# Optimization experiments

Hardware: AMD Instinct MI355X
Metric: run time of the kernel (lower is better)

Reference implementation:

```python
"""Hybrid decoder layer (Hymba-style parallel head groups) with DeepNorm post-normalisation.

Per layer i (post-norm, alpha = (2*DEPTH)**0.25):
  h <- LN_a(alpha*h + 0.5*SwiGLU_1(h))                 macaron half-step FFN
  u  = h @ W_in                                         single combined projection, columns split by head group
  att = MoBA block-sparse causal attention (16 heads) with shared T5 relative-position bias
  rw  = RWKV-7 time mixing (16 heads, 64x64 matrix state per head)
  h <- LN_b(alpha*h + concat(att, rw) @ W_out)
  h <- LN_c(alpha*h + 0.5*SwiGLU_2(h))                 macaron half-step FFN
  h <- LN_d(alpha*h + sigmoid(h @ W_g + b_g) * (p[i] @ W_p))   per-layer input embedding

Inputs: x (BATCH, SEQ, D_MODEL), p (DEPTH, BATCH, SEQ, 256), per-layer parameters stacked on a
leading DEPTH axis, one relative-bias table (32, 16) shared by all layers.
Output: (BATCH, SEQ, D_MODEL).
"""
import math
import jax
import jax.numpy as jnp
from jax import lax

D_MODEL = 2048
BATCH = 2
SEQ = 4096
DEPTH = 1

HEAD_DIM = 64
ATT_HEADS = 16
RWKV_HEADS = 16
ATT_WIDTH = ATT_HEADS * HEAD_DIM
RWKV_WIDTH = RWKV_HEADS * HEAD_DIM
MIX_WIDTH = ATT_WIDTH + RWKV_WIDTH
MOBA_BLOCK = 256
MOBA_TOPK = 3
Q_CHUNK = 128
REL_BUCKETS = 32
REL_MAX_DIST = 128
DECAY_LORA = 64
AAA_LORA = 64
GATE_LORA = 160
RWKV_COLS = 3 * RWKV_WIDTH + DECAY_LORA + AAA_LORA + GATE_LORA
IN_COLS = 3 * ATT_WIDTH + RWKV_COLS
D_FF = 5632
PLE_DIM = 256
LN_EPS = 1e-5
GN_EPS = 64e-5
NEG = -1e30
DEEPNORM_ALPHA = (2 * DEPTH) ** 0.25
DEEPNORM_BETA = (8 * DEPTH) ** -0.25


def layer_norm(x, g, b):
    xf = x.astype(jnp.float32)
    mu = xf.mean(-1, keepdims=True)
    var = jnp.square(xf - mu).mean(-1, keepdims=True)
    return (xf - mu) * lax.rsqrt(var + LN_EPS) * g + b


def swiglu(x, w_gate, w_up, w_down):
    return (jax.nn.silu(x @ w_gate) * (x @ w_up)) @ w_down


def rel_bucket(dist):
    max_exact = REL_BUCKETS // 2
    n = jnp.maximum(dist, 0)
    nf = jnp.maximum(n, 1).astype(jnp.float32)
    large = max_exact + (jnp.log(nf / max_exact) / math.log(REL_MAX_DIST / max_exact)
                         * (REL_BUCKETS - max_exact)).astype(jnp.int32)
    large = jnp.minimum(large, REL_BUCKETS - 1)
    return jnp.where(n < max_exact, n, large)


def moba_attention(q, k, v, rel_bias):
    B, H, S, Dh = q.shape
    nb = -(-S // MOBA_BLOCK)
    pad = nb * MOBA_BLOCK - S
    kp = jnp.pad(k, ((0, 0), (0, 0), (0, pad), (0, 0)))
    vp = jnp.pad(v, ((0, 0), (0, 0), (0, pad), (0, 0)))
    k_blk = kp.reshape(B, H, nb, MOBA_BLOCK, Dh)
    v_blk = vp.reshape(B, H, nb, MOBA_BLOCK, Dh)
    k_mean = k_blk.mean(axis=3)
    topk = min(MOBA_TOPK, nb)
    bias_hb = rel_bias.T.astype(jnp.float32)
    head_idx = jnp.arange(H)[None, :, None, None, None]
    offs = jnp.arange(MOBA_BLOCK)
    scale = Dh ** -0.5
    gather = jax.vmap(jax.vmap(lambda blocks, idx: blocks[idx]))

    def chunk(c):
        q0 = c * Q_CHUNK
        qc = lax.dynamic_slice_in_dim(q, q0, Q_CHUNK, axis=2)
        q_pos = q0 + jnp.arange(Q_CHUNK)
        own = q0 // MOBA_BLOCK
        gate = jnp.einsum('bhqd,bhnd->bhqn', qc, k_mean)
        gate = jnp.where(jnp.arange(nb) < own, gate, -jnp.inf)
        _, sel = lax.top_k(gate, topk)
        sel_ok = jnp.arange(topk) < own
        ks = gather(k_blk, sel)
        vs = gather(v_blk, sel)
        s_sel = jnp.einsum('bhqd,bhqnld->bhqnl', qc, ks) * scale
        k_pos_sel = sel[..., None] * MOBA_BLOCK + offs
        b_sel = bias_hb[head_idx, rel_bucket(q_pos[None, None, :, None, None] - k_pos_sel)]
        s_sel = jnp.where(sel_ok[:, None], s_sel + b_sel, NEG)
        k_own = lax.dynamic_slice_in_dim(kp, own * MOBA_BLOCK, MOBA_BLOCK, axis=2)
        v_own = lax.dynamic_slice_in_dim(vp, own * MOBA_BLOCK, MOBA_BLOCK, axis=2)
        dist_own = q_pos[:, None] - (own * MOBA_BLOCK + offs)[None, :]
        s_own = jnp.einsum('bhqd,bhld->bhql', qc, k_own) * scale
        s_own = jnp.where(dist_own >= 0, s_own + bias_hb[:, rel_bucket(dist_own)], NEG)
        n_sel = topk * MOBA_BLOCK
        logits = jnp.concatenate([s_sel.reshape(B, H, Q_CHUNK, n_sel), s_own], axis=-1)
        probs = jax.nn.softmax(logits, axis=-1)
        p_sel = probs[..., :n_sel].reshape(B, H, Q_CHUNK, topk, MOBA_BLOCK)
        p_own = probs[..., n_sel:]
        return (jnp.einsum('bhqnl,bhqnld->bhqd', p_sel, vs)
                + jnp.einsum('bhql,bhld->bhqd', p_own, v_own))

    outs = lax.map(chunk, jnp.arange(S // Q_CHUNK))
    return outs.transpose(1, 2, 0, 3, 4).reshape(B, H, S, Dh)


def rwkv7_time_mix(u, shift_mix, w0, w2, a0, a2, g2, k_k, k_a, r_k, gn_g, gn_b):
    u = u.astype(jnp.float32)
    B, S, _ = u.shape
    H, N, C = RWKV_HEADS, HEAD_DIM, RWKV_WIDTH
    prev = jnp.pad(u, ((0, 0), (1, 0), (0, 0)))[:, :-1]
    u = u + (prev - u) * shift_mix
    r = u[..., 0:C]
    k = u[..., C:2 * C]
    v = u[..., 2 * C:3 * C]
    wd = u[..., 3 * C:3 * C + DECAY_LORA]
    ad = u[..., 3 * C + DECAY_LORA:3 * C + DECAY_LORA + AAA_LORA]
    gd = u[..., 3 * C + DECAY_LORA + AAA_LORA:]
    w_log = -jax.nn.softplus(-(w0 + jnp.tanh(wd) @ w2)) - 0.5
    decay = jnp.exp(-jnp.exp(w_log))
    a = jax.nn.sigmoid(a0 + ad @ a2)
    g = jax.nn.sigmoid(gd) @ g2
    kk = (k * k_k).reshape(B, S, H, N)
    kk = kk / jnp.maximum(jnp.linalg.norm(kk, axis=-1, keepdims=True), 1e-12)
    k = k * (1.0 + (a - 1.0) * k_a)
    hd = lambda t: t.reshape(B, S, H, N)
    r_h, k_h, v_h, w_h, a_h = hd(r), hd(k), hd(v), hd(decay), hd(a)

    def step(state, inp):
        r_t, w_t, k_t, v_t, aa_t, bb_t = inp
        sa = jnp.einsum('bhij,bhj->bhi', state, aa_t)
        state = (state * w_t[:, :, None, :] + sa[..., None] * bb_t[:, :, None, :]
                 + v_t[..., None] * k_t[:, :, None, :])
        return state, jnp.einsum('bhij,bhj->bhi', state, r_t)

    xs = tuple(t.transpose(1, 0, 2, 3) for t in (r_h, w_h, k_h, v_h, -kk, kk * a_h))
    _, ys = lax.scan(step, jnp.zeros((B, H, N, N), jnp.float32), xs)
    y = ys.transpose(1, 0, 2, 3)
    mu = y.mean(-1, keepdims=True)
    var = jnp.square(y - mu).mean(-1, keepdims=True)
    y = ((y - mu) * lax.rsqrt(var + GN_EPS)).reshape(B, S, C) * gn_g + gn_b
    bonus = (r_h * k_h * r_k).sum(-1, keepdims=True) * v_h
    return (y + bonus.reshape(B, S, C)) * g


def setup_inputs(seed: int = 0) -> dict:
    key = jax.random.key(seed)
    ks = iter(jax.random.split(key, 40))
    nrm = lambda shape, s: jax.random.normal(next(ks), shape, jnp.float32) * s
    gain = lambda shape: 1.0 + nrm(shape, 0.02)
    L = DEPTH
    col_scale = jnp.concatenate([
        jnp.ones((2 * ATT_WIDTH,), jnp.float32),
        jnp.full((ATT_WIDTH,), DEEPNORM_BETA, jnp.float32),
        jnp.ones((2 * RWKV_WIDTH,), jnp.float32),
        jnp.full((RWKV_WIDTH,), DEEPNORM_BETA, jnp.float32),
        jnp.ones((DECAY_LORA + AAA_LORA + GATE_LORA,), jnp.float32)])
    return {
        "x": nrm((BATCH, SEQ, D_MODEL), 1.0),
        "p": nrm((DEPTH, BATCH, SEQ, PLE_DIM), 1.0),
        "ffn1_w_gate": nrm((L, D_MODEL, D_FF), D_MODEL ** -0.5),
        "ffn1_w_up": nrm((L, D_MODEL, D_FF), D_MODEL ** -0.5),
        "ffn1_w_down": nrm((L, D_FF, D_MODEL), DEEPNORM_BETA * D_FF ** -0.5),
        "ln1_g": gain((L, D_MODEL)),
        "ln1_b": nrm((L, D_MODEL), 0.02),
        "w_in": nrm((L, D_MODEL, IN_COLS), D_MODEL ** -0.5) * col_scale,
        "rel_bias": nrm((REL_BUCKETS, ATT_HEADS), 0.5),
        "shift_mix": jax.random.uniform(next(ks), (L, RWKV_COLS), jnp.float32),
        "decay_w0": jax.random.uniform(next(ks), (L, RWKV_WIDTH), jnp.float32, -6.0, 1.0),
        "decay_w2": nrm((L, DECAY_LORA, RWKV_WIDTH), 0.5 * DECAY_LORA ** -0.5),
        "a_a0": nrm((L, RWKV_WIDTH), 0.1),
        "a_a2": nrm((L, AAA_LORA, RWKV_WIDTH), 0.5 * AAA_LORA ** -0.5),
        "gate_g2": nrm((L, GATE_LORA, RWKV_WIDTH), GATE_LORA ** -0.5),
        "k_k": 0.85 + nrm((L, RWKV_WIDTH), 0.05),
        "k_a": 1.0 + nrm((L, RWKV_WIDTH), 0.05),
        "r_k": nrm((L, RWKV_HEADS, HEAD_DIM), 0.1),
        "gn_g": gain((L, RWKV_WIDTH)),
        "gn_b": nrm((L, RWKV_WIDTH), 0.02),
        "w_out": nrm((L, MIX_WIDTH, D_MODEL), DEEPNORM_BETA * MIX_WIDTH ** -0.5),
        "ln2_g": gain((L, D_MODEL)),
        "ln2_b": nrm((L, D_MODEL), 0.02),
        "ffn2_w_gate": nrm((L, D_MODEL, D_FF), D_MODEL ** -0.5),
        "ffn2_w_up": nrm((L, D_MODEL, D_FF), D_MODEL ** -0.5),
        "ffn2_w_down": nrm((L, D_FF, D_MODEL), DEEPNORM_BETA * D_FF ** -0.5),
        "ln3_g": gain((L, D_MODEL)),
        "ln3_b": nrm((L, D_MODEL), 0.02),
        "ple_w_up": nrm((L, PLE_DIM, D_MODEL), DEEPNORM_BETA * PLE_DIM ** -0.5),
        "ple_w_gate": nrm((L, D_MODEL, D_MODEL), D_MODEL ** -0.5),
        "ple_b_gate": nrm((L, D_MODEL), 0.02),
        "ln4_g": gain((L, D_MODEL)),
        "ln4_b": nrm((L, D_MODEL), 0.02),
    }


def reference(x, p, ffn1_w_gate, ffn1_w_up, ffn1_w_down, ln1_g, ln1_b, w_in, rel_bias,
              shift_mix, decay_w0, decay_w2, a_a0, a_a2, gate_g2, k_k, k_a, r_k, gn_g, gn_b,
              w_out, ln2_g, ln2_b, ffn2_w_gate, ffn2_w_up, ffn2_w_down, ln3_g, ln3_b,
              ple_w_up, ple_w_gate, ple_b_gate, ln4_g, ln4_b):
    B, S, _ = x.shape
    h = x.astype(jnp.float32)
    alpha = DEEPNORM_ALPHA
    for i in range(DEPTH):
        h = layer_norm(alpha * h + 0.5 * swiglu(h, ffn1_w_gate[i], ffn1_w_up[i], ffn1_w_down[i]),
                       ln1_g[i], ln1_b[i])
        u = (h @ w_in[i]).astype(jnp.float32)
        heads = lambda t: t.reshape(B, S, ATT_HEADS, HEAD_DIM).transpose(0, 2, 1, 3)
        q = heads(u[..., 0:ATT_WIDTH])
        k = heads(u[..., ATT_WIDTH:2 * ATT_WIDTH])
        v = heads(u[..., 2 * ATT_WIDTH:3 * ATT_WIDTH])
        att = moba_attention(q, k, v, rel_bias)
        att = att.transpose(0, 2, 1, 3).reshape(B, S, ATT_WIDTH)
        rw = rwkv7_time_mix(u[..., 3 * ATT_WIDTH:], shift_mix[i], decay_w0[i], decay_w2[i],
                            a_a0[i], a_a2[i], gate_g2[i], k_k[i], k_a[i], r_k[i], gn_g[i], gn_b[i])
        mix = jnp.concatenate([att, rw], axis=-1) @ w_out[i]
        h = layer_norm(alpha * h + mix, ln2_g[i], ln2_b[i])
        h = layer_norm(alpha * h + 0.5 * swiglu(h, ffn2_w_gate[i], ffn2_w_up[i], ffn2_w_down[i]),
                       ln3_g[i], ln3_b[i])
        e = p[i].astype(jnp.float32) @ ple_w_up[i]
        gate = jax.nn.sigmoid(h @ ple_w_gate[i] + ple_b_gate[i])
        h = layer_norm(alpha * h + gate * e, ln4_g[i], ln4_b[i])
    return h.astype(x.dtype)
```

## Files before the change

kernel.hip:

```cpp
#include <hip/hip_runtime.h>
#include <cstdio>
#include <cstdint>
namespace pg8 {
#define PG8_LAS __attribute__((address_space(3)))
typedef unsigned short bf16_t;
typedef short bf16x8 __attribute__((ext_vector_type(8)));
typedef float f32x4 __attribute__((ext_vector_type(4)));
typedef unsigned u32x4 __attribute__((ext_vector_type(4)));
constexpr int BM = 256, BK = 64, HALF = 128, HTB = HALF * BK * 2  , STAGE_BYTES = 8 * HTB, NXCD = 8, WGM = 8;

__host__ __device__ __forceinline__ int lds_byte(int r, int c) { const int st = (r >> 4) * 2 + (c >> 5), rr = r & 15, cc = c & 31, ob = rr * 64 + cc * 2; return st * 1024 + (ob ^ (((ob >> 9) & 1) << 5)); }
__host__ __device__ __forceinline__ void stage_rc(int b, int& R, int& C) { const int st = b / 1024, sb = b % 1024, swz = sb ^ (((sb >> 9) & 1) << 5); R = (st >> 1) * 16 + swz / 64; C = (st & 1) * 32 + (swz % 64) / 2; }
__host__ __device__ __forceinline__ int perm32(int rho) { const int n = rho >> 4, i = rho & 15; return 8 * (i >> 2) + 4 * n + (i & 3); }

struct Unit { int pm, pn; };
struct Gemm { const bf16_t* A; const bf16_t* Bt; int M, N, K; };

struct StaticOrder {
    int nM, nN, nwg, G, c;
    __host__ __device__ void init(int M, int N, int G_, int c_) { nM = M / BM; nN = N / BM; nwg = nM * nN; G = G_; c = c_; }
    __host__ __device__ bool next(int i, Unit& u) const {
        const long L = (long)i * G + c; if (L >= nwg) return false;
        int wgid = (int)L; { const int q = nwg / NXCD, r = nwg % NXCD, xcd = wgid % NXCD, off = wgid / NXCD; wgid = (xcd < r ? xcd * (q + 1) : r * (q + 1) + (xcd - r) * q) + off; }
        const int nig = WGM * nN, gid = wgid / nig, fm = gid * WGM, gsz = (nM - fm) < WGM ? (nM - fm) : WGM;
        u.pm = fm + ((wgid % nig) % gsz); u.pn = (wgid % nig) / gsz; return true;
    }
    __device__ __forceinline__ void a_ready(const Unit&) const {}
    __device__ __forceinline__ void done(const Unit&) const {}
};

__device__ __forceinline__ unsigned cvt_pk_bf16(float lo, float hi) { unsigned r; asm volatile("v_cvt_pk_bf16_f32 %0, %1, %2" : "=v"(r) : "v"(lo), "v"(hi)); return r; }
typedef float f32x2 __attribute__((ext_vector_type(2)));
__device__ __forceinline__ f32x2 gelu_pk(f32x2 v) {
    const f32x2 av = __builtin_elementwise_abs(v), d = av * 0.2316418882f + 1.0f;
    f32x2 t; t.x = __builtin_amdgcn_rcpf(d.x); t.y = __builtin_amdgcn_rcpf(d.y);
    f32x2 q = t * 0.5307027145f + (-0.7265760135f); q = q * t + 0.7107068705f; q = q * t + (-0.142248368f); q = q * t + 0.127414796f; q = q * t;
    const f32x2 s = (v * v) * (-0.72134752044f);
    f32x2 e; e.x = __builtin_amdgcn_exp2f(s.x); e.y = __builtin_amdgcn_exp2f(s.y);
    const f32x2 m = v * (q * e), r = v - m;
    f32x2 o; o.x = v.x < 0.f ? m.x : r.x; o.y = v.y < 0.f ? m.y : r.y; return o;
}

template <int ACT  > struct EpiBf16 {
    static constexpr bool PERM = true, AFTER_DRAIN = false; static_assert(ACT == 0 || ACT == 1, "EpiBf16: ACT is 0 (none) or 1 (gelu_pk)");
    bf16_t* O; int ldc; const float* bias; int split_cols; size_t split_stride; float scale0;
    __device__ __forceinline__ void operator()(const f32x4 (&acc)[2][2][4][2], const Unit& u, int wr, int wc, int fr, int fq) const {
        const int row0 = u.pm * BM + wr * 64 + fr; int colt = u.pn * BM; bf16_t* base = O;
        float sc = 1.f; if (split_cols) { const int t = colt / split_cols; base += (size_t)t * split_stride; colt -= t * split_cols; if (t == 0) sc = scale0; }
        const int col0 = colt + wc * 32 + 8 * fq, bcol0 = u.pn * BM + wc * 32 + 8 * fq;
        f32x4 bv[2][2];
#pragma unroll
        for (int bj = 0; bj < 2; ++bj)
#pragma unroll
            for (int n = 0; n < 2; ++n) bv[bj][n] = bias ? *(const f32x4*)(bias + bcol0 + bj * HALF + 4 * n) : (f32x4){0.f, 0.f, 0.f, 0.f};
#pragma unroll
        for (int ai = 0; ai < 2; ++ai)
#pragma unroll
            for (int m = 0; m < 4; ++m) { bf16_t* rowp = base + (size_t)(row0 + ai * HALF + m * 16) * ldc + col0;
#pragma unroll
                for (int bj = 0; bj < 2; ++bj) { f32x4 v0 = acc[ai][bj][m][0] + bv[bj][0], v1 = acc[ai][bj][m][1] + bv[bj][1];
                    if (ACT == 1) { f32x2 a = gelu_pk((f32x2){v0[0], v0[1]}), b = gelu_pk((f32x2){v0[2], v0[3]}), c = gelu_pk((f32x2){v1[0], v1[1]}), d = gelu_pk((f32x2){v1[2], v1[3]});
                        v0 = (f32x4){a.x, a.y, b.x, b.y}; v1 = (f32x4){c.x, c.y, d.x, d.y}; }
                    v0 = v0 * sc; v1 = v1 * sc; u32x4 w; w.x = cvt_pk_bf16(v0[0], v0[1]); w.y = cvt_pk_bf16(v0[2], v0[3]); w.z = cvt_pk_bf16(v1[0], v1[1]); w.w = cvt_pk_bf16(v1[2], v1[3]);
                    *(u32x4*)(rowp + bj * HALF) = w; } }
    }
};
__device__ __forceinline__ float sigmoid_f(float x) { return __builtin_amdgcn_rcpf(1.0f + __builtin_amdgcn_exp2f(-1.4426950408889634f * x)); }
struct EpiSwiGLU {
    static constexpr bool PERM = true, AFTER_DRAIN = false;
    bf16_t* O; int ldc;
    __device__ __forceinline__ void operator()(const f32x4 (&acc)[2][2][4][2], const Unit& u, int wr, int wc, int fr, int fq) const {
        const int row0 = u.pm * BM + wr * 64 + fr; const int col0 = u.pn * HALF + wc * 32 + 8 * fq;
#pragma unroll
        for (int ai = 0; ai < 2; ++ai)
#pragma unroll
            for (int m = 0; m < 4; ++m) { bf16_t* rowp = O + (size_t)(row0 + ai * HALF + m * 16) * ldc + col0;
                const f32x4 g0 = acc[ai][0][m][0], g1 = acc[ai][0][m][1], u0 = acc[ai][1][m][0], u1 = acc[ai][1][m][1];
                f32x4 h0, h1;
#pragma unroll
                for (int i = 0; i < 4; ++i) { h0[i] = g0[i] * sigmoid_f(g0[i]) * u0[i]; h1[i] = g1[i] * sigmoid_f(g1[i]) * u1[i]; }
                u32x4 w; w.x = cvt_pk_bf16(h0[0], h0[1]); w.y = cvt_pk_bf16(h0[2], h0[3]); w.z = cvt_pk_bf16(h1[0], h1[1]); w.w = cvt_pk_bf16(h1[2], h1[3]);
                *(u32x4*)rowp = w; }
    }
};
struct EpiResid {
    static constexpr bool PERM = false, AFTER_DRAIN = false;
    const float* base; float* out; int ldc; float alpha, s;
    __device__ __forceinline__ void operator()(const f32x4 (&acc)[2][2][4][2], const Unit& u, int wr, int wc, int fr, int fq) const {
        const int col0 = u.pn * BM + wc * 32 + 4 * fq;
#pragma unroll
        for (int ai = 0; ai < 2; ++ai)
#pragma unroll
            for (int m = 0; m < 4; ++m) { const size_t off = (size_t)(u.pm * BM + ai * HALF + wr * 64 + m * 16 + fr) * ldc + col0;
#pragma unroll
                for (int bj = 0; bj < 2; ++bj)
#pragma unroll
                    for (int n = 0; n < 2; ++n) { const f32x4 bs = *(const f32x4*)(base + off + bj * HALF + n * 16);
                        *(f32x4*)(out + off + bj * HALF + n * 16) = bs * alpha + acc[ai][bj][m][n] * s; }
                if (m & 1) asm volatile("" ::: "memory"); }
    }
};
struct EpiPle {
    static constexpr bool PERM = false, AFTER_DRAIN = false;
    const float* base; float* out; const bf16_t* e; const float* bias; int ldc; float alpha;
    __device__ __forceinline__ void operator()(const f32x4 (&acc)[2][2][4][2], const Unit& u, int wr, int wc, int fr, int fq) const {
        typedef unsigned u32x2v __attribute__((ext_vector_type(2)));
        const int col0 = u.pn * BM + wc * 32 + 4 * fq;
        f32x4 bv[2][2];
#pragma unroll
        for (int bj = 0; bj < 2; ++bj)
#pragma unroll
            for (int n = 0; n < 2; ++n) bv[bj][n] = *(const f32x4*)(bias + col0 + bj * HALF + n * 16);
#pragma unroll
        for (int ai = 0; ai < 2; ++ai)
#pragma unroll
            for (int m = 0; m < 4; ++m) { const size_t off = (size_t)(u.pm * BM + ai * HALF + wr * 64 + m * 16 + fr) * ldc + col0;
#pragma unroll
                for (int bj = 0; bj < 2; ++bj)
#pragma unroll
                    for (int n = 0; n < 2; ++n) { const f32x4 bs = *(const f32x4*)(base + off + bj * HALF + n * 16);
                        const u32x2v ew = *(const u32x2v*)(e + off + bj * HALF + n * 16);
                        f32x4 ev; ev[0] = __uint_as_float(ew.x << 16); ev[1] = __uint_as_float(ew.x & 0xffff0000u); ev[2] = __uint_as_float(ew.y << 16); ev[3] = __uint_as_float(ew.y & 0xffff0000u);
                        const f32x4 a = acc[ai][bj][m][n] + bv[bj][n]; f32x4 o;
#pragma unroll
                        for (int i = 0; i < 4; ++i) o[i] = bs[i] * alpha + sigmoid_f(a[i]) * ev[i];
                        *(f32x4*)(out + off + bj * HALF + n * 16) = o; }
                if (m & 1) asm volatile("" ::: "memory"); }
    }
};
template <class Epi, class Sched, bool ALIGN_EPI = false, bool SP2 = false>
__device__ __forceinline__ void gemm_phase(PG8_LAS unsigned char* lds, const Gemm g, const Sched& S, const Epi& E) {
    const int tid = threadIdx.x, wid = __builtin_amdgcn_readfirstlane(tid >> 6), lane = tid & 63, wr = wid >> 2, wc = wid & 3, fr = lane & 15, fq = lane >> 4;
    const int K = g.K, nt = K / BK;
    unsigned voffA[2], voffB[2];
#pragma unroll
    for (int i = 0; i < 2; ++i) { int R, C; stage_rc(tid * 16 + i * 8192, R, C); const int Rb = Epi::PERM ? ((R & ~31) + perm32(R & 31)) : R;
        voffA[i] = (unsigned)(R * K + C) * 2u; voffB[i] = (unsigned)(Rb * K + C) * 2u; }
    const size_t kstep = (size_t)(BK * 2);
    const size_t hstep = (size_t)HALF * K * 2;
    const size_t tstep = 2 * hstep;
    const unsigned ldsw = (unsigned)wid * 1024u;
    const int aoff = lds_byte(wr * 64 + fr, fq * 8), boff = lds_byte(wc * 32 + fr, fq * 8);
#define PG8_SA(b, h) (((b) * 2 + (h)) * HTB)
#define PG8_SB(b, h) ((4 + (b) * 2 + (h)) * HTB)
#define PG8_STAGE(bufoff, gbase, voff) do { _Pragma("unroll") for (int _i = 0; _i < 2; ++_i) \
        __builtin_amdgcn_global_load_lds((const unsigned*)((const char*)(gbase) + (voff)[_i]), (PG8_LAS unsigned*)(lds + (bufoff) + ldsw + _i * 8192), 16, 0, 0); } while (0)
#define PG8_LDA(dst, b, h) do { _Pragma("unroll") for (int m = 0; m < 4; ++m) _Pragma("unroll") for (int k = 0; k < 2; ++k) dst[m][k] = *(const PG8_LAS bf16x8*)(lds + PG8_SA(b, h) + aoff + m * 2048 + k * 1024); } while (0)
#define PG8_LDB(dst, b, h) do { _Pragma("unroll") for (int n = 0; n < 2; ++n) _Pragma("unroll") for (int k = 0; k < 2; ++k) dst[n][k] = *(const PG8_LAS bf16x8*)(lds + PG8_SB(b, h) + boff + n * 2048 + k * 1024); } while (0)
#define PG8_MMA(ai, bj, At, Bt) do { __builtin_amdgcn_s_setprio(1); _Pragma("unroll") for (int m = 0; m < 4; ++m) _Pragma("unroll") for (int n = 0; n < 2; ++n) _Pragma("unroll") for (int k = 0; k < 2; ++k) \
        acc[ai][bj][m][n] = __builtin_amdgcn_mfma_f32_16x16x32_bf16(Bt[n][k], At[m][k], acc[ai][bj][m][n], 0, 0, 0); __builtin_amdgcn_s_setprio(0); } while (0)
#define PG8_WAIT_V(n) asm volatile("s_waitcnt vmcnt(" #n ")" ::: "memory")
#define PG8_WAIT_L(n) asm volatile("s_waitcnt lgkmcnt(" #n ")" ::: "memory")
#define PG8_BAR __builtin_amdgcn_s_barrier()
#define PG8_SCHED __builtin_amdgcn_sched_barrier(0)
    Unit cur, nxt; int ui = 0;
    if (!S.next(0, cur)) return;
    f32x4 acc[2][2][4][2];
#pragma unroll
    for (int a = 0; a < 2; ++a)
#pragma unroll
        for (int b = 0; b < 2; ++b)
#pragma unroll
            for (int m = 0; m < 4; ++m)
#pragma unroll
                for (int n = 0; n < 2; ++n) acc[a][b][m][n] = (f32x4){0.f, 0.f, 0.f, 0.f};
    bf16x8 At[4][2], B0[2][2], B1[2][2];
    const char* cA = (const char*)g.A + (size_t)cur.pm * tstep; const char* cB = (const char*)g.Bt + (size_t)cur.pn * tstep;
    S.a_ready(cur);
    if constexpr (SP2) {
        PG8_STAGE(PG8_SB(0, 0), cB, voffB); PG8_STAGE(PG8_SB(0, 1), cB + hstep, voffB); PG8_STAGE(PG8_SA(0, 0), cA, voffA); PG8_STAGE(PG8_SA(0, 1), cA + hstep, voffA);
        if (wr == 1) PG8_BAR;
        PG8_WAIT_V(2); PG8_BAR;
        PG8_STAGE(PG8_SB(1, 0), cB + kstep, voffB); PG8_STAGE(PG8_SA(1, 0), cA + kstep, voffA); PG8_STAGE(PG8_SB(1, 1), cB + hstep + kstep, voffB);
        PG8_WAIT_V(6); PG8_BAR;
    } else {
        PG8_STAGE(PG8_SB(0, 0), cB, voffB); PG8_STAGE(PG8_SA(0, 0), cA, voffA); PG8_STAGE(PG8_SB(0, 1), cB + hstep, voffB); PG8_STAGE(PG8_SA(0, 1), cA + hstep, voffA);
        if (wr == 1) PG8_BAR;
        PG8_WAIT_V(4); PG8_BAR;
        PG8_STAGE(PG8_SB(1, 0), cB + kstep, voffB); PG8_STAGE(PG8_SA(1, 0), cA + kstep, voffA); PG8_STAGE(PG8_SB(1, 1), cB + hstep + kstep, voffB);
        PG8_WAIT_V(6); PG8_BAR;
    }
    for (;;) {
        const bool has_next = S.next(ui + 1, nxt);
        const char* nA = has_next ? (const char*)g.A + (size_t)nxt.pm * tstep : cA; const char* nB = has_next ? (const char*)g.Bt + (size_t)nxt.pn * tstep : cB;
        for (int t = 0; t < nt; t += 2) {
            const bool last = (t == nt - 2);
            const char* a1 = cA + (size_t)(t + 1) * kstep;
            const char* a2 = last ? nA : cA + (size_t)(t + 2) * kstep; const char* b2 = last ? nB : cB + (size_t)(t + 2) * kstep;
            const char* a3 = a2 + kstep; const char* b3 = b2 + kstep;
            if (last && has_next) S.a_ready(nxt);
            if constexpr (SP2) {
            PG8_LDB(B0, 0, 0); PG8_LDB(B1, 0, 1); PG8_SCHED; PG8_LDA(At, 0, 0); PG8_STAGE(PG8_SA(1, 1), a1 + hstep, voffA);
            PG8_WAIT_V(8); PG8_WAIT_L(0); PG8_BAR; PG8_MMA(0, 0, At, B0); PG8_MMA(0, 1, At, B1); PG8_BAR; PG8_SCHED;
            PG8_LDA(At, 0, 1); PG8_STAGE(PG8_SB(0, 0), b2, voffB); PG8_STAGE(PG8_SB(0, 1), b2 + hstep, voffB); PG8_STAGE(PG8_SA(0, 0), a2, voffA);
            PG8_WAIT_V(8); PG8_WAIT_L(0); PG8_BAR; PG8_MMA(1, 0, At, B0); PG8_MMA(1, 1, At, B1); PG8_BAR; PG8_SCHED;
            PG8_LDB(B0, 1, 0); PG8_LDB(B1, 1, 1); PG8_SCHED; PG8_LDA(At, 1, 0); PG8_STAGE(PG8_SA(0, 1), a2 + hstep, voffA);
            PG8_WAIT_V(8); PG8_WAIT_L(0); PG8_BAR; PG8_MMA(0, 0, At, B0); PG8_MMA(0, 1, At, B1); PG8_BAR; PG8_SCHED;
            PG8_LDA(At, 1, 1); PG8_STAGE(PG8_SB(1, 0), b3, voffB); PG8_STAGE(PG8_SB(1, 1), b3 + hstep, voffB); PG8_STAGE(PG8_SA(1, 0), a3, voffA);
            PG8_WAIT_V(8); PG8_WAIT_L(0); PG8_BAR; PG8_MMA(1, 0, At, B0); PG8_MMA(1, 1, At, B1); PG8_BAR; PG8_SCHED;
            } else {
            PG8_LDB(B0, 0, 0); PG8_SCHED; PG8_LDA(At, 0, 0); PG8_STAGE(PG8_SA(1, 1), a1 + hstep, voffA);
            PG8_WAIT_L(8); PG8_BAR; PG8_WAIT_L(0); PG8_MMA(0, 0, At, B0); PG8_BAR; PG8_SCHED;
            PG8_LDB(B1, 0, 1); PG8_STAGE(PG8_SB(0, 0), b2, voffB);
            PG8_BAR; PG8_WAIT_L(0); PG8_MMA(0, 1, At, B1); PG8_BAR;
            PG8_LDA(At, 0, 1); PG8_STAGE(PG8_SA(0, 0), a2, voffA);
            PG8_BAR; PG8_WAIT_L(0); PG8_MMA(1, 0, At, B0); PG8_BAR; PG8_SCHED;
            PG8_STAGE(PG8_SB(0, 1), b2 + hstep, voffB);
            PG8_WAIT_V(6); PG8_BAR; PG8_MMA(1, 1, At, B1); PG8_BAR;
            PG8_LDB(B0, 1, 0); PG8_SCHED; PG8_LDA(At, 1, 0); PG8_STAGE(PG8_SA(0, 1), a2 + hstep, voffA);
            PG8_WAIT_L(8); PG8_BAR; PG8_WAIT_L(0); PG8_MMA(0, 0, At, B0); PG8_BAR; PG8_SCHED;
            PG8_LDB(B1, 1, 1); PG8_STAGE(PG8_SB(1, 0), b3, voffB);
            PG8_BAR; PG8_WAIT_L(0); PG8_MMA(0, 1, At, B1); PG8_BAR;
            PG8_LDA(At, 1, 1); PG8_STAGE(PG8_SA(1, 0), a3, voffA);
            PG8_BAR; PG8_WAIT_L(0); PG8_MMA(1, 0, At, B0); PG8_BAR; PG8_SCHED;
            PG8_STAGE(PG8_SB(1, 1), b3 + hstep, voffB);
            PG8_WAIT_V(6); PG8_BAR; PG8_MMA(1, 1, At, B1); PG8_BAR;
            }
        }
        if constexpr (ALIGN_EPI) { if (wr == 0) PG8_BAR; }
        if constexpr (!Epi::AFTER_DRAIN) { E(acc, cur, wr, wc, fr, fq); S.done(cur); }
        if (!has_next) break;
#pragma unroll
        for (int a = 0; a < 2; ++a)
#pragma unroll
            for (int b = 0; b < 2; ++b)
#pragma unroll
                for (int m = 0; m < 4; ++m)
#pragma unroll
                    for (int n = 0; n < 2; ++n) acc[a][b][m][n] = (f32x4){0.f, 0.f, 0.f, 0.f};
        cur = nxt; cA = nA; cB = nB; ++ui;
        if constexpr (ALIGN_EPI) { if (wr == 1) PG8_BAR; }
    }
    PG8_WAIT_V(0);
    if constexpr (!ALIGN_EPI) { if (wr == 0) PG8_BAR; }
    PG8_BAR;
    if constexpr (Epi::AFTER_DRAIN) { E.fused(acc, cur, wr, wc, fr, fq, lds, wid, lane); S.done(cur); }
#undef PG8_SA
#undef PG8_SB
#undef PG8_STAGE
#undef PG8_LDA
#undef PG8_LDB
#undef PG8_MMA
#undef PG8_WAIT_V
#undef PG8_WAIT_L
#undef PG8_BAR
#undef PG8_SCHED
}
}

constexpr int NWAVES = 8, NT = NWAVES * 64;
constexpr int BATCH = 2, SEQ = 4096, DM = 2048, M = BATCH * SEQ;
constexpr int DFF = 5632, NGU = 2 * DFF;
constexpr int INC = 6432, INP = 6656;
constexpr int AW = 1024, RW = 1024, NH = 16, HD = 64;
constexpr int PLE = 256;
constexpr int UQ = 0, UK = 1024, UV = 2048, UR = 3072;
constexpr float LN_EPS = 1e-5f, GN_EPS = 64e-5f;
constexpr float ALPHA = 1.189207115002721f;
constexpr float LOG2E = 1.4426950408889634f;

constexpr size_t MiB = 1u << 20;
constexpr size_t WS_CTL = 0, CTL_ZERO_BYTES = 1 * MiB;
constexpr size_t WS_WGU = 2 * MiB;
constexpr size_t WS_WD = 46 * MiB;
constexpr size_t WS_WIN = 68 * MiB;
constexpr size_t WS_WOUT = 94 * MiB;
constexpr size_t WS_WPG = 102 * MiB;
constexpr size_t WS_WPU = 110 * MiB;
constexpr size_t WS_SMALL = 111 * MiB;
constexpr size_t WS_XB = 112 * MiB;
constexpr size_t WS_BIG = 144 * MiB;
constexpr size_t WS_MIX = 248 * MiB;
constexpr size_t WS_SCAN = 280 * MiB;
constexpr size_t WS_PB = 392 * MiB;
constexpr size_t WS_END = 396 * MiB;
constexpr size_t SM_W2T = 0, SM_A2T = 131072, SM_G2T = 262144, SM_KMEAN = 655360;
constexpr size_t WS_BONUS = 1 * MiB;
static_assert(SM_G2T + 1024 * 192 * 2 <= SM_KMEAN && SM_KMEAN + 2 * 16 * 16 * 64 * 2 <= MiB, "small map");
constexpr int CW_TMO = 0, CW_BAR = 4096, CW_QUEUE = 8192;

constexpr int RING_BYTES = 131072;
constexpr int LDSCTL_OFF = RING_BYTES, MISC_OFF = LDSCTL_OFF + 320;
constexpr int LDS_BYTES = 147456;

#define GAS __attribute__((address_space(1)))
#define LAS __attribute__((address_space(3)))
typedef unsigned short bf16;
typedef unsigned v4u __attribute__((ext_vector_type(4)));
typedef unsigned v2u __attribute__((ext_vector_type(2)));
typedef float f32x4 __attribute__((ext_vector_type(4)));
typedef float f32x16 __attribute__((ext_vector_type(16)));
typedef short bf16x8 __attribute__((ext_vector_type(8)));
typedef short s16x4 __attribute__((ext_vector_type(4)));
typedef GAS unsigned gu32;
#define RLX_AGENT __ATOMIC_RELAXED, __HIP_MEMORY_SCOPE_AGENT
#define LDS_WAIT() asm volatile("s_waitcnt lgkmcnt(0)" ::: "memory")
#define VM_WAIT() asm volatile("s_waitcnt vmcnt(0)" ::: "memory")
__device__ __forceinline__ unsigned f2bf(float f) { unsigned u = __builtin_bit_cast(unsigned, f); return (u + 0x7fffu + ((u >> 16) & 1u)) >> 16; }
__device__ __forceinline__ unsigned pk2(float lo, float hi) { return f2bf(lo) | (f2bf(hi) << 16); }
__device__ __forceinline__ float bf2f(unsigned short b) { return __uint_as_float((unsigned)b << 16); }
__device__ __forceinline__ float bflo(unsigned w) { return __uint_as_float(w << 16); }
__device__ __forceinline__ float bfhi(unsigned w) { return __uint_as_float(w & 0xffff0000u); }

#define XB_TMO      128
#define XB_XCNT(j)  (256  + 64 * (j))
#define XB_XSUB(j)  (1280 + 64 * (j))
#define XB_XGEN(j)  (2304 + 64 * (j))
#define XB_TOP      3328
#define XB_TOPGEN   3392
#define XCD_BAR_WORDS 3456
#define XB_SPIN_CAP (1u << 18)
__device__ __forceinline__ unsigned xb_ld(unsigned* p)              { return __hip_atomic_load(p, __ATOMIC_RELAXED, __HIP_MEMORY_SCOPE_AGENT); }
__device__ __forceinline__ unsigned xb_add(unsigned* p, unsigned v) { return __hip_atomic_fetch_add(p, v, __ATOMIC_RELAXED, __HIP_MEMORY_SCOPE_AGENT); }
__device__ __forceinline__ unsigned xb_xcc_id() { return (unsigned)__builtin_amdgcn_s_getreg((3 << 11) | 20) & 0xFu; }
#define XB_SPIN(cond, bar) do { unsigned _sp = 0; while (cond) { __builtin_amdgcn_s_sleep(1); \
    if ((++_sp & 255u) == 0u) { if (xb_ld(&(bar)[XB_TMO])) break; if (_sp > XB_SPIN_CAP) { atomicAdd(&(bar)[XB_TMO], 1u); break; } } } } while (0)
struct XcdBarrier { unsigned* bar; unsigned x; volatile LAS unsigned* st; };
__device__ __forceinline__ XcdBarrier xcd_barrier_post(unsigned* bar, volatile LAS unsigned* st) {
    XcdBarrier b; b.bar = bar; b.x = xb_xcc_id(); b.st = st;
    if (threadIdx.x == 0) (void)xb_add(&bar[XB_XCNT(b.x)], 1u);
    return b;
}
__device__ __forceinline__ void xcd_barrier_complete(unsigned* bar, unsigned x, unsigned& nloc, unsigned& nx) {
    const unsigned G = gridDim.x * gridDim.y * gridDim.z;
    unsigned sum, cnt, mine, sp = 0u;
    for (;;) {
        sum = 0u; cnt = 0u; mine = 0u;
#pragma unroll
        for (unsigned j = 0; j < 16; ++j) { const unsigned c = xb_ld(&bar[XB_XCNT(j)]); sum += c; cnt += (c > 0u) ? 1u : 0u; mine = (j == x) ? c : mine; }
        if (sum == G) break;
        __builtin_amdgcn_s_sleep(1);
        if ((++sp & 255u) == 0u) { if (xb_ld(&bar[XB_TMO])) break; if (sp > XB_SPIN_CAP) { atomicAdd(&bar[XB_TMO], 1u); break; } }
    }
    nloc = mine > 0u ? mine : 1u; nx = cnt > 0u ? cnt : 1u;
}
__device__ __forceinline__ void xcd_barrier(const XcdBarrier& b) {
    asm volatile("s_waitcnt vmcnt(0)" ::: "memory");
    __syncthreads();
    if (threadIdx.x == 0) {
        unsigned* bar = b.bar;
        __builtin_amdgcn_s_waitcnt(0);
        unsigned nloc = b.st[0], nx = b.st[1];
        if (nloc == 0u) { xcd_barrier_complete(bar, b.x, nloc, nx); b.st[0] = nloc; b.st[1] = nx; }
        const unsigned old = xb_add(&bar[XB_XSUB(b.x)], 1u);
        const unsigned gen = old / nloc;
        if (old + 1u == (gen + 1u) * nloc) {
            __builtin_amdgcn_fence(__ATOMIC_RELEASE, "agent");
            asm volatile("s_waitcnt vmcnt(0)" ::: "memory");
            const unsigned og = xb_add(&bar[XB_TOP], 1u);
            const unsigned tg = og / nx;
            if (og + 1u == (tg + 1u) * nx) xb_add(&bar[XB_TOPGEN], 1u);
            else XB_SPIN(xb_ld(&bar[XB_TOPGEN]) == tg, bar);
            __builtin_amdgcn_fence(__ATOMIC_ACQUIRE, "agent");
            xb_add(&bar[XB_XGEN(b.x)], 1u);
            asm volatile("s_waitcnt vmcnt(0)" ::: "memory");
        } else {
            XB_SPIN(xb_ld(&bar[XB_XGEN(b.x)]) == gen, bar);
            __builtin_amdgcn_fence(__ATOMIC_ACQUIRE, "agent");
            asm volatile("s_waitcnt vmcnt(0)" ::: "memory");
        }
    }
    __syncthreads();
}

struct Args { const float* in[33]; float* out; unsigned char* ws; int ph_lo, ph_hi; };
struct Frame {
    LAS unsigned char* lds;
    int tid, lane, wave, G, bid;
    const float* const* in;
    float* hz;
    unsigned char* ws;
};
__device__ __forceinline__ float wave_sum(float v) {
#pragma unroll
    for (int o = 1; o < 64; o <<= 1) v += __shfl_xor(v, o);
    return v;
}

struct TrItem { f32x4 v[8]; };
__device__ __forceinline__ void tr_load(TrItem& T, const float* W, int Kvalid, int N, int k0, int n0, int lane) {
#pragma unroll
    for (int i = 0; i < 8; ++i) { const int kk = (lane >> 3) + 8 * i; T.v[i] = (f32x4){0.f, 0.f, 0.f, 0.f}; if (k0 + kk < Kvalid) T.v[i] = *(const GAS f32x4*)(W + (size_t)(k0 + kk) * N + n0 + 4 * (lane & 7)); }
}
__device__ __forceinline__ void tr_store(const TrItem& T, bf16* WT, int ldo, int orow0, LAS float* scr, int k0, int lane) {
#pragma unroll
    for (int i = 0; i < 8; ++i) { const int kk = (lane >> 3) + 8 * i; LAS float* d = scr + kk * 33 + 4 * (lane & 7); d[0] = T.v[i][0]; d[1] = T.v[i][1]; d[2] = T.v[i][2]; d[3] = T.v[i][3]; }
    LDS_WAIT(); asm volatile("" ::: "memory");
    const int c = lane & 7;
#pragma unroll
    for (int j = 0; j < 4; ++j) { const int n = (lane >> 3) + 8 * j; const LAS float* s = scr + (8 * c) * 33 + n;
        v4u o; o.x = pk2(s[0 * 33], s[1 * 33]); o.y = pk2(s[2 * 33], s[3 * 33]); o.z = pk2(s[4 * 33], s[5 * 33]); o.w = pk2(s[6 * 33], s[7 * 33]);
        *(GAS v4u*)(WT + (size_t)(orow0 + n) * ldo + k0 + 8 * c) = o; }
    LDS_WAIT(); asm volatile("" ::: "memory");
}
__device__ __forceinline__ void transpose_job(Frame& F, const float* W, int Kvalid, int Kpad, int N, bf16* WT, int ldo, int mode, int& base) {
    LAS float* scr = (LAS float*)(F.lds + F.wave * 16384);
    const int gw = F.bid * NWAVES + F.wave, NGW = F.G * NWAVES;
    const int nblk = N / 32, items = (Kpad / 64) * nblk;
    const int first = (gw - base % NGW + NGW) % NGW;
#define TR_DECODE(it, k0_, n0_, orow_) const int k0_ = 64 * ((it) / nblk), n0_ = 32 * ((it) % nblk), orow_ = (mode == 0) ? n0_ : ((n0_ >> 7) * 256 + (mode == 2 ? 128 : 0) + (n0_ & 127))
    TrItem A, B;
    int it = first;
    if (it < items) { TR_DECODE(it, k0, n0, orow); (void)orow; tr_load(A, W, Kvalid, N, k0, n0, F.lane); }
    while (it < items) {
        { const int nx = it + NGW; if (nx < items) { TR_DECODE(nx, k1, n1, orow1); (void)orow1; tr_load(B, W, Kvalid, N, k1, n1, F.lane); }
          TR_DECODE(it, k0, n0, orow); (void)n0; tr_store(A, WT, ldo, orow, scr, k0, F.lane); it = nx; }
        if (it >= items) break;
        { const int nx = it + NGW; if (nx < items) { TR_DECODE(nx, k1, n1, orow1); (void)orow1; tr_load(A, W, Kvalid, N, k1, n1, F.lane); }
          TR_DECODE(it, k0, n0, orow); (void)n0; tr_store(B, WT, ldo, orow, scr, k0, F.lane); it = nx; }
    }
#undef TR_DECODE
    base += items;
}
__device__ __forceinline__ void convert_bf16(Frame& F, const float* src, bf16* dst, size_t n) {
    const size_t gt = (size_t)F.bid * NT + F.tid, NGT = (size_t)F.G * NT, n8 = n / 8;
    for (size_t i = gt; i < n8; i += 4 * NGT) { f32x4 a[4], b[4];
#pragma unroll
        for (int u = 0; u < 4; ++u) if (i + u * NGT < n8) { a[u] = *(const GAS f32x4*)(src + (i + u * NGT) * 8); b[u] = *(const GAS f32x4*)(src + (i + u * NGT) * 8 + 4); }
#pragma unroll
        for (int u = 0; u < 4; ++u) if (i + u * NGT < n8) { v4u o; o.x = pk2(a[u][0], a[u][1]); o.y = pk2(a[u][2], a[u][3]); o.z = pk2(b[u][0], b[u][1]); o.w = pk2(b[u][2], b[u][3]); *(GAS v4u*)(dst + (i + u * NGT) * 8) = o; } }
}
__device__ __forceinline__ void ffn_weights(Frame& F, int gi, int ui, int di, int& base) {
    transpose_job(F, F.in[gi], DM, DM, DFF, (bf16*)(F.ws + WS_WGU), DM, 1, base);
    transpose_job(F, F.in[ui], DM, DM, DFF, (bf16*)(F.ws + WS_WGU), DM, 2, base);
    transpose_job(F, F.in[di], DFF, DFF, DM, (bf16*)(F.ws + WS_WD), DFF, 0, base);
}

template <bool WRITE_BF16>
__device__ __forceinline__ void ln_phase(Frame& F, float* hz, const float* g, const float* b, bf16* hb) {
    const int gw = F.bid * NWAVES + F.wave, NGW = F.G * NWAVES;
    f32x4 gv[8], bv[8];
#pragma unroll
    for (int j = 0; j < 8; ++j) { gv[j] = *(const GAS f32x4*)(g + F.lane * 4 + 256 * j); bv[j] = *(const GAS f32x4*)(b + F.lane * 4 + 256 * j); }
    for (int m = gw; m < M; m += NGW) {
        GAS f32x4* xr = (GAS f32x4*)(hz + (size_t)m * DM) + F.lane;
        f32x4 v[8]; float s = 0.f;
#pragma unroll
        for (int j = 0; j < 8; ++j) { v[j] = xr[64 * j]; s += (v[j][0] + v[j][1]) + (v[j][2] + v[j][3]); }
        const float mean = wave_sum(s) * (1.f / DM); float s2 = 0.f;
#pragma unroll
        for (int j = 0; j < 8; ++j) { v[j] = v[j] - mean; s2 += (v[j][0] * v[j][0] + v[j][1] * v[j][1]) + (v[j][2] * v[j][2] + v[j][3] * v[j][3]); }
        const float rstd = 1.f / sqrtf(wave_sum(s2) * (1.f / DM) + LN_EPS);
#pragma unroll
        for (int j = 0; j < 8; ++j) { v[j] = v[j] * rstd * gv[j] + bv[j]; xr[64 * j] = v[j]; }
        if (WRITE_BF16) { GAS v2u* o8 = (GAS v2u*)(hb + (size_t)m * DM) + F.lane;
#pragma unroll
            for (int j = 0; j < 8; ++j) { v2u w; w.x = pk2(v[j][0], v[j][1]); w.y = pk2(v[j][2], v[j][3]); o8[64 * j] = w; } }
    }
}

__device__ __forceinline__ int crow(int r, int hi) { return (r & 3) + 8 * (r >> 2) + 4 * hi; }
__device__ __forceinline__ float red32(float v) {
#pragma unroll
    for (int o = 1; o < 32; o <<= 1) v += __shfl_xor(v, o);
    return v;
}
__device__ __forceinline__ void kmean_tasks(Frame& F) {
    const bf16* ub = (const bf16*)(F.ws + WS_BIG); bf16* km = (bf16*)(F.ws + WS_SMALL + SM_KMEAN);
    const int gw = F.bid * NWAVES + F.wave, NGW = F.G * NWAVES;
    for (int task = gw; task < BATCH * 16 * NH; task += NGW) {
        const int b = task >> 8, blk = (task >> 4) & 15, h = task & 15;
        const bf16* p = ub + (size_t)(b * SEQ + blk * 256) * INP + UK + h * HD + F.lane;
        float s0 = 0.f, s1 = 0.f, s2 = 0.f, s3 = 0.f;
#pragma unroll 4
        for (int i = 0; i < 256; i += 4) { s0 += bf2f(p[(size_t)i * INP]); s1 += bf2f(p[(size_t)(i + 1) * INP]); s2 += bf2f(p[(size_t)(i + 2) * INP]); s3 += bf2f(p[(size_t)(i + 3) * INP]); }
        km[((b * NH + h) * 16 + blk) * HD + F.lane] = (bf16)f2bf(((s0 + s1) + (s2 + s3)) * (1.f / 256.f));
    }
}
__device__ __forceinline__ void shifted4(const bf16* ucol  , bool first_is_seq_start, float mix, float (&o)[4]) {
    float pv = first_is_seq_start ? 0.f : bf2f(*(ucol - INP));
#pragma unroll
    for (int i = 0; i < 4; ++i) { const float c = bf2f(ucol[(size_t)i * INP]); o[i] = c + (pv - c) * mix; pv = c; }
}
constexpr int PA_W = 0, PA_A = 4608, PA_G = 9216, PA_PITCH = 144, PG_PITCH = 400;
__device__ __forceinline__ void prep_tile(Frame& F, int tile) {
    const bf16* ub = (const bf16*)(F.ws + WS_BIG);
    const int m0 = tile * 32;
    const float* shift_mix = F.in[9];
    LAS unsigned char* L = F.lds;
    for (int idx = F.tid; idx < 32 * 288; idx += NT) {
        const int t = idx / 288, k = idx - t * 288, m = m0 + t;
        const bf16* up = ub + (size_t)m * INP + UR + 3072 + k;
        const float cur = bf2f(*up), prev = ((m & (SEQ - 1)) == 0) ? 0.f : bf2f(*(up - INP));
        const float us = cur + (prev - cur) * shift_mix[3072 + k];
        if (k < 64) { const float e2 = __expf(2.f * us); *(LAS bf16*)(L + PA_W + t * PA_PITCH + k * 2) = (bf16)f2bf(1.f - 2.f / (e2 + 1.f)); }
        else if (k < 128) *(LAS bf16*)(L + PA_A + t * PA_PITCH + (k - 64) * 2) = (bf16)f2bf(us);
        else *(LAS bf16*)(L + PA_G + t * PG_PITCH + (k - 128) * 2) = (bf16)f2bf(1.f / (1.f + __expf(-us)));
    }
    for (int idx = F.tid; idx < 32 * 32; idx += NT) *(LAS bf16*)(L + PA_G + (idx >> 5) * PG_PITCH + (160 + (idx & 31)) * 2) = 0;
    __syncthreads();
    const bf16* w2t = (const bf16*)(F.ws + WS_SMALL + SM_W2T); const bf16* a2t = (const bf16*)(F.ws + WS_SMALL + SM_A2T); const bf16* g2t = (const bf16*)(F.ws + WS_SMALL + SM_G2T);
    const float *w0 = F.in[10], *a0 = F.in[12], *k_k = F.in[15], *k_a = F.in[16], *r_k = F.in[17];
    bf16* SR = (bf16*)(F.ws + WS_SCAN); bf16* SE = SR + (size_t)M * RW; bf16* SKP = SE + (size_t)M * RW; bf16* SV = SKP + (size_t)M * RW;
    bf16* SKK = SV + (size_t)M * RW; bf16* SBB = SKK + (size_t)M * RW; bf16* SGG = SBB + (size_t)M * RW;
    float* bonus = (float*)(F.ws + WS_BONUS);
    const int r32 = F.lane & 31, hi = F.lane >> 5;
    const bool seq0 = (m0 & (SEQ - 1)) == 0;
    for (int hp = 0; hp < 2; ++hp) {
        const int head = 2 * F.wave + hp;
        float n2[16], bon[16];
#pragma unroll
        for (int r = 0; r < 16; ++r) { n2[r] = 0.f; bon[r] = 0.f; }
        for (int nt = 0; nt < 2; ++nt) {
            const int c = head * 64 + 32 * nt + r32;
            f32x16 accA = {};
#pragma unroll
            for (int ks = 0; ks < 4; ++ks) { const bf16x8 af = *(const LAS bf16x8*)(L + PA_A + r32 * PA_PITCH + (16 * ks + 8 * hi) * 2); const bf16x8 bfr = *(const GAS bf16x8*)(a2t + c * 64 + 16 * ks + 8 * hi);
                accA = __builtin_amdgcn_mfma_f32_32x32x16_bf16(af, bfr, accA, 0, 0, 0); }
            const float a0c = a0[c], kkc = k_k[c], kac = k_a[c], rkc = r_k[c], mixr = shift_mix[c], mixk = shift_mix[1024 + c];
#pragma unroll
            for (int g = 0; g < 4; ++g) { const int tb = 8 * g + 4 * hi; float rr[4], kr[4];
                shifted4(ub + (size_t)(m0 + tb) * INP + UR + c, seq0 && tb == 0, mixr, rr);
                shifted4(ub + (size_t)(m0 + tb) * INP + UR + 1024 + c, seq0 && tb == 0, mixk, kr);
#pragma unroll
                for (int i = 0; i < 4; ++i) { const int r = 4 * g + i; const float a = 1.f / (1.f + __expf(-(a0c + accA[r])));
                    const float kq = kr[i] * kkc; n2[r] += kq * kq; bon[r] += rr[i] * kr[i] * (1.f + (a - 1.f) * kac) * rkc; } }
        }
        float inv[16];
#pragma unroll
        for (int r = 0; r < 16; ++r) { const float s = red32(n2[r]); inv[r] = 1.f / fmaxf(sqrtf(s), 1e-12f); bon[r] = red32(bon[r]); }
        if (r32 == 0) {
#pragma unroll
            for (int r = 0; r < 16; ++r) bonus[(size_t)(m0 + crow(r, hi)) * NH + head] = bon[r]; }
        for (int nt = 0; nt < 2; ++nt) {
            const int c = head * 64 + 32 * nt + r32;
            f32x16 accA = {}, accW = {}, accG = {};
#pragma unroll
            for (int ks = 0; ks < 4; ++ks) { const bf16x8 af = *(const LAS bf16x8*)(L + PA_A + r32 * PA_PITCH + (16 * ks + 8 * hi) * 2); const bf16x8 bfr = *(const GAS bf16x8*)(a2t + c * 64 + 16 * ks + 8 * hi);
                accA = __builtin_amdgcn_mfma_f32_32x32x16_bf16(af, bfr, accA, 0, 0, 0);
                const bf16x8 wf = *(const LAS bf16x8*)(L + PA_W + r32 * PA_PITCH + (16 * ks + 8 * hi) * 2); const bf16x8 bw = *(const GAS bf16x8*)(w2t + c * 64 + 16 * ks + 8 * hi);
                accW = __builtin_amdgcn_mfma_f32_32x32x16_bf16(wf, bw, accW, 0, 0, 0); }
#pragma unroll
            for (int ks = 0; ks < 12; ++ks) { const bf16x8 gf = *(const LAS bf16x8*)(L + PA_G + r32 * PG_PITCH + (16 * ks + 8 * hi) * 2); const bf16x8 bg = *(const GAS bf16x8*)(g2t + c * 192 + 16 * ks + 8 * hi);
                accG = __builtin_amdgcn_mfma_f32_32x32x16_bf16(gf, bg, accG, 0, 0, 0); }
            const float a0c = a0[c], w0c = w0[c], kkc = k_k[c], kac = k_a[c], mixr = shift_mix[c], mixk = shift_mix[1024 + c], mixv = shift_mix[2048 + c];
#pragma unroll
            for (int g = 0; g < 4; ++g) { const int tb = 8 * g + 4 * hi; float rr[4], kr[4], vr[4];
                shifted4(ub + (size_t)(m0 + tb) * INP + UR + c, seq0 && tb == 0, mixr, rr);
                shifted4(ub + (size_t)(m0 + tb) * INP + UR + 1024 + c, seq0 && tb == 0, mixk, kr);
                shifted4(ub + (size_t)(m0 + tb) * INP + UR + 2048 + c, seq0 && tb == 0, mixv, vr);
#pragma unroll
                for (int i = 0; i < 4; ++i) { const int r = 4 * g + i; const size_t o = (size_t)(m0 + tb + i) * RW + c;
                    const float a = 1.f / (1.f + __expf(-(a0c + accA[r])));
                    const float x = -(w0c + accW[r]);
                    const float sp = fmaxf(x, 0.f) + __logf(1.f + __expf(-fabsf(x)));
                    const float e = __expf(-sp - 0.5f);
                    const float kk = kr[i] * kkc * inv[r], kp = kr[i] * (1.f + (a - 1.f) * kac);
                    SR[o] = (bf16)f2bf(rr[i]); SE[o] = (bf16)f2bf(e); SKP[o] = (bf16)f2bf(kp); SV[o] = (bf16)f2bf(vr[i]);
                    SKK[o] = (bf16)f2bf(kk); SBB[o] = (bf16)f2bf(kk * a); SGG[o] = (bf16)f2bf(accG[r]); } }
        }
    }
    __syncthreads();
}

__device__ __forceinline__ s16x4 vtr(const LAS unsigned char* p) { typedef short v4i16_t __attribute__((ext_vector_type(4))); return __builtin_bit_cast(s16x4, __builtin_amdgcn_ds_read_tr16_b64_v4i16((LAS v4i16_t*)p)); }
constexpr int CP = 144, CMB = 64 * CP;
enum { C_AT = 0, C_BT, C_KT, C_RT, C_BP, C_KP, C_VV, C_Q0, C_Q1, C_X0, C_X1, C_AK, C_BR, C_KR, C_NSLOT };
static_assert(C_NSLOT * CMB <= RING_BYTES, "chunk pre-pass LDS");
constexpr int C_SMALL = 132096;
constexpr size_t CH_UNIT = 32768, CH_TT = 0, CH_PT = 8192, CH_HT = 16384, CH_YV = 24576;
__device__ __forceinline__ bf16x8 trfrag(const LAS unsigned char* Mt, int k0, int c0, int lane) {
    const LAS unsigned char* p = Mt + (k0 + 8 * (lane >> 5) + ((lane & 15) >> 2)) * CP + (c0 + 16 * ((lane >> 4) & 1) + 4 * (lane & 3)) * 2;
    const s16x4 lo = vtr(p), hh = vtr(p + 4 * CP);
    return (bf16x8){lo[0], lo[1], lo[2], lo[3], hh[0], hh[1], hh[2], hh[3]};
}
template <bool A_TR, bool B_TR>
__device__ __forceinline__ f32x16 tile_mm(const LAS unsigned char* A, int r0, const LAS unsigned char* B, int c0, f32x16 acc, int lane) {
    const int r32 = lane & 31, hi = lane >> 5;
#pragma unroll
    for (int ks = 0; ks < 4; ++ks) {
        const bf16x8 af = A_TR ? trfrag(A, 16 * ks, r0, lane) : *(const LAS bf16x8*)(A + (r0 + r32) * CP + (16 * ks + 8 * hi) * 2);
        const bf16x8 bf = B_TR ? trfrag(B, 16 * ks, c0, lane) : *(const LAS bf16x8*)(B + (c0 + r32) * CP + (16 * ks + 8 * hi) * 2);
        acc = __builtin_amdgcn_mfma_f32_32x32x16_bf16(af, bf, acc, 0, 0, 0);
    }
    return acc;
}
__device__ __forceinline__ void tile_store_lds(LAS unsigned char* Z, int r0, int c0, const f32x16& v, int lane) {
    const int r32 = lane & 31, hi = lane >> 5;
#pragma unroll
    for (int r = 0; r < 16; ++r) *(LAS bf16*)(Z + (r0 + crow(r, hi)) * CP + (c0 + r32) * 2) = (bf16)f2bf(v[r]);
}
__device__ __forceinline__ void tile_store_glb_t(bf16* G, int r0, int c0, const f32x16& v, int lane) {
    const int r32 = lane & 31, hi = lane >> 5;
#pragma unroll
    for (int g = 0; g < 4; ++g) { v2u w; w.x = pk2(v[4 * g], v[4 * g + 1]); w.y = pk2(v[4 * g + 2], v[4 * g + 3]);
        *(GAS v2u*)(G + (size_t)(c0 + r32) * 64 + r0 + 8 * g + 4 * hi) = w; }
}
__device__ __forceinline__ void chunk_prepass(Frame& F, int unit) {
    const int bh = unit >> 6, c = unit & 63, b = bh >> 4, h = bh & 15;
    const size_t m0 = (size_t)b * SEQ + (size_t)c * 64;
    const bf16* SR = (const bf16*)(F.ws + WS_SCAN);
    LAS unsigned char* L = F.lds;
    LAS float* totals = (LAS float*)(L + C_SMALL); LAS float* gend = totals + 512;
    bf16* CH = (bf16*)(F.ws + WS_WGU + (size_t)unit * CH_UNIT);
    const int lane = F.lane, w = F.wave, r32 = lane & 31, hi = lane >> 5;
    {
        const int j = F.tid & 63, tg = F.tid >> 6;
        float r_[8], e_[8], kp_[8], v_[8], kk_[8], bb_[8];
#pragma unroll
        for (int i = 0; i < 8; ++i) { const size_t o = (m0 + 8 * tg + i) * RW + h * HD + j;
            r_[i] = bf2f(SR[o]); e_[i] = bf2f(SR[(size_t)M * RW + o]); kp_[i] = bf2f(SR[(size_t)2 * M * RW + o]); v_[i] = bf2f(SR[(size_t)3 * M * RW + o]);
            kk_[i] = bf2f(SR[(size_t)4 * M * RW + o]); bb_[i] = bf2f(SR[(size_t)5 * M * RW + o]); }
        float cs[8]; cs[0] = e_[0];
#pragma unroll
        for (int i = 1; i < 8; ++i) cs[i] = cs[i - 1] + e_[i];
        totals[tg * 64 + j] = cs[7];
        __syncthreads();
        float pre = 0.f, tot = 0.f;
#pragma unroll
        for (int g = 0; g < 8; ++g) { const float t_ = totals[g * 64 + j]; tot += t_; if (g < tg) pre += t_; }
        if (tg == 0) gend[j] = __expf(-tot);
#pragma unroll
        for (int i = 0; i < 8; ++i) { const int t = 8 * tg + i; const float ct = pre + cs[i];
            const float Gt = __expf(-ct), Gp = __expf(-(ct - e_[i])), iG = __expf(ct), gE = __expf(ct - tot);
            const int o = t * CP + j * 2;
            *(LAS bf16*)(L + C_AT * CMB + o) = (bf16)f2bf(-kk_[i] * Gp);
            *(LAS bf16*)(L + C_BT * CMB + o) = (bf16)f2bf(bb_[i] * iG);
            *(LAS bf16*)(L + C_KT * CMB + o) = (bf16)f2bf(kp_[i] * iG);
            *(LAS bf16*)(L + C_RT * CMB + o) = (bf16)f2bf(r_[i] * Gt);
            *(LAS bf16*)(L + C_BP * CMB + o) = (bf16)f2bf(bb_[i] * gE);
            *(LAS bf16*)(L + C_KP * CMB + o) = (bf16)f2bf(kp_[i] * gE);
            *(LAS bf16*)(L + C_VV * CMB + o) = (bf16)f2bf(v_[i]);
            *(LAS bf16*)(L + C_X0 * CMB + o) = (t == j) ? (bf16)0x3f80 : (bf16)0; }
        __syncthreads();
    }
    {
        const int p = w >> 1, tr = w & 1;
        const LAS unsigned char* A = L + ((p & 1) ? C_KT : C_BT) * CMB; const LAS unsigned char* B = L + ((p >> 1) ? C_RT : C_AT) * CMB;
        LAS unsigned char* Z = L + (p == 0 ? C_Q0 : p == 1 ? C_AK : p == 2 ? C_BR : C_KR) * CMB;
#pragma unroll
        for (int tc = 0; tc < 2; ++tc) { f32x16 acc = {};
            if (tr <= tc) { acc = tile_mm<false, false>(A, 32 * tr, B, 32 * tc, acc, lane);
#pragma unroll
                for (int r = 0; r < 16; ++r) { const int s_ = 32 * tr + crow(r, hi), t_ = 32 * tc + r32; const bool keep = (p < 2) ? (s_ < t_) : (s_ <= t_); acc[r] = keep ? acc[r] : 0.f; } }
            tile_store_lds(Z, 32 * tr, 32 * tc, acc, lane); }
        __syncthreads();
    }
    {
        const int tr = (w >> 1) & 1, tc = w & 1; f32x16 xacc = {};
        if (w < 4 && tr == tc) {
#pragma unroll
            for (int r = 0; r < 16; ++r) xacc[r] = (crow(r, hi) == r32) ? 1.f : 0.f; }
#pragma unroll 1
        for (int k = 0; k < 6; ++k) {
            const LAS unsigned char* Xc = L + ((k & 1) ? C_X1 : C_X0) * CMB; const LAS unsigned char* Qc = L + ((k & 1) ? C_Q1 : C_Q0) * CMB;
            LAS unsigned char* Xn = L + ((k & 1) ? C_X0 : C_X1) * CMB; LAS unsigned char* Qn = L + ((k & 1) ? C_Q0 : C_Q1) * CMB;
            if (w < 4) { if (tr <= tc) xacc = tile_mm<false, true>(Xc, 32 * tr, Qc, 32 * tc, xacc, lane);
                tile_store_lds(Xn, 32 * tr, 32 * tc, xacc, lane); }
            else if (k < 5) { f32x16 q = {}; if (tr <= tc) q = tile_mm<false, true>(Qc, 32 * tr, Qc, 32 * tc, q, lane);
                tile_store_lds(Qn, 32 * tr, 32 * tc, q, lane); }
            __syncthreads();
        }
    }
    {
        const int tr = (w >> 1) & 1, tc = w & 1; f32x16 acc = {};
        if (w < 4) { acc = tile_mm<true, true>(L + C_AT * CMB, 32 * tr, L + C_X0 * CMB, 32 * tc, acc, lane); tile_store_lds(L + C_BT * CMB, 32 * tr, 32 * tc, acc, lane); }
        else { if (tr <= tc) acc = tile_mm<false, true>(L + C_AK * CMB, 32 * tr, L + C_X0 * CMB, 32 * tc, acc, lane); tile_store_lds(L + C_KT * CMB, 32 * tr, 32 * tc, acc, lane); }
        __syncthreads();
    }
    {
        const int p = w >> 1, tr = w & 1;
        const LAS unsigned char* A = L + ((p & 1) ? C_KT : C_BT) * CMB; const LAS unsigned char* B = L + ((p >> 1) ? C_BR : C_BP) * CMB;
#pragma unroll
        for (int tc = 0; tc < 2; ++tc) { f32x16 acc = {};
            acc = tile_mm<false, true>(A, 32 * tr, B, 32 * tc, acc, lane);
            if (p == 0) {
#pragma unroll
                for (int r = 0; r < 16; ++r) if (32 * tr + crow(r, hi) == 32 * tc + r32) acc[r] += gend[32 * tc + r32];
                tile_store_glb_t(CH + CH_TT / 2, 32 * tr, 32 * tc, acc, lane);
            } else if (p == 1) {
#pragma unroll
                for (int r = 0; r < 16; ++r) acc[r] += bf2f(*(const LAS bf16*)(L + C_KP * CMB + (32 * tr + crow(r, hi)) * CP + (32 * tc + r32) * 2));
                tile_store_lds(L + C_Q0 * CMB, 32 * tr, 32 * tc, acc, lane);
            } else if (p == 2) {
#pragma unroll
                for (int g = 0; g < 4; ++g) { const v2u rw_ = *(const LAS v2u*)(L + C_RT * CMB + (32 * tc + r32) * CP + (32 * tr + 8 * g + 4 * hi) * 2);
                    acc[4 * g] += bflo(rw_.x); acc[4 * g + 1] += bfhi(rw_.x); acc[4 * g + 2] += bflo(rw_.y); acc[4 * g + 3] += bfhi(rw_.y); }
                tile_store_glb_t(CH + CH_PT / 2, 32 * tr, 32 * tc, acc, lane);
            } else {
#pragma unroll
                for (int r = 0; r < 16; ++r) acc[r] += bf2f(*(const LAS bf16*)(L + C_KR * CMB + (32 * tr + crow(r, hi)) * CP + (32 * tc + r32) * 2));
                tile_store_lds(L + C_Q1 * CMB, 32 * tr, 32 * tc, acc, lane);
            } }
        __syncthreads();
    }
    {
        const int tr = (w >> 1) & 1, tc = w & 1; f32x16 acc = {};
        acc = tile_mm<true, true>(L + C_VV * CMB, 32 * tr, L + ((w < 4) ? C_Q0 : C_Q1) * CMB, 32 * tc, acc, lane);
        tile_store_glb_t(CH + ((w < 4) ? CH_HT : CH_YV) / 2, 32 * tr, 32 * tc, acc, lane);
        __syncthreads();
    }
}
__device__ __forceinline__ void chunk_scan(Frame& F, int bh) {
    const int b = bh >> 4, h = bh & 15;
    LAS unsigned char* L = F.lds;
    float* Y = (float*)(F.ws + WS_XB);
    const int lane = F.lane, w = F.wave, r32 = lane & 31, hi = lane >> 5;
    const int tr = (w >> 1) & 1, tc = w & 1; const bool isS = w < 4;
    for (int i = F.tid; i < 2 * CMB / 4; i += NT) ((LAS unsigned*)L)[i] = 0u;
    const bf16* CHb = (const bf16*)(F.ws + WS_WGU + (size_t)(bh * 64) * CH_UNIT);
    const bf16* Bsrc = CHb + (isS ? CH_TT : CH_PT) / 2 + (size_t)(32 * tc + r32) * 64 + 8 * hi;
    const bf16* Csrc = CHb + (isS ? CH_HT : CH_YV) / 2 + (size_t)(32 * tc + r32) * 64 + 32 * tr + 4 * hi;
    bf16x8 bf0[4], bf1[4], bf2[4], bf3[4]; v2u ci0[4], ci1[4], ci2[4], ci3[4];
#define CS_LOAD(BF, CI, cc) do { _Pragma("unroll") for (int ks = 0; ks < 4; ++ks) BF[ks] = *(const GAS bf16x8*)(Bsrc + (size_t)(cc) * (CH_UNIT / 2) + 16 * ks); \
        _Pragma("unroll") for (int g = 0; g < 4; ++g) CI[g] = *(const GAS v2u*)(Csrc + (size_t)(cc) * (CH_UNIT / 2) + 8 * g); } while (0)
#define CS_STEP(BF, CI, c) do { \
        const LAS unsigned char* Sc = L + ((c) & 1) * CMB; LAS unsigned char* Sn = L + (((c) & 1) ^ 1) * CMB; \
        f32x16 acc; \
        _Pragma("unroll") for (int g = 0; g < 4; ++g) { acc[4 * g] = bflo(CI[g].x); acc[4 * g + 1] = bfhi(CI[g].x); acc[4 * g + 2] = bflo(CI[g].y); acc[4 * g + 3] = bfhi(CI[g].y); } \
        _Pragma("unroll") for (int ks = 0; ks < 4; ++ks) acc = __builtin_amdgcn_mfma_f32_32x32x16_bf16(trfrag(Sc, 16 * ks, 32 * tr, lane), BF[ks], acc, 0, 0, 0); \
        if ((c) + 4 < 64) CS_LOAD(BF, CI, (c) + 4); \
        if (isS) { \
            _Pragma("unroll") for (int g = 0; g < 4; ++g) { v2u o; o.x = pk2(acc[4 * g], acc[4 * g + 1]); o.y = pk2(acc[4 * g + 2], acc[4 * g + 3]); \
                *(LAS v2u*)(Sn + (32 * tc + r32) * CP + (32 * tr + 8 * g + 4 * hi) * 2) = o; } \
        } else { \
            float* yp = Y + ((size_t)b * SEQ + (size_t)(c) * 64 + 32 * tc + r32) * RW + h * HD + 32 * tr + 4 * hi; \
            _Pragma("unroll") for (int g = 0; g < 4; ++g) *(GAS f32x4*)(yp + 8 * g) = (f32x4){acc[4 * g], acc[4 * g + 1], acc[4 * g + 2], acc[4 * g + 3]}; \
        } \
        asm volatile("s_waitcnt lgkmcnt(0)" ::: "memory"); __builtin_amdgcn_s_barrier(); asm volatile("" ::: "memory"); } while (0)
    CS_LOAD(bf0, ci0, 0); CS_LOAD(bf1, ci1, 1); CS_LOAD(bf2, ci2, 2); CS_LOAD(bf3, ci3, 3);
    __syncthreads();
#pragma unroll 1
    for (int c = 0; c < 64; c += 4) { CS_STEP(bf0, ci0, c); CS_STEP(bf1, ci1, c + 1); CS_STEP(bf2, ci2, c + 2); CS_STEP(bf3, ci3, c + 3); }
    __syncthreads();
#undef CS_STEP
#undef CS_LOAD
}
__device__ __forceinline__ void rw_finalize(Frame& F) {
    const int gw = F.bid * NWAVES + F.wave, NGW = F.G * NWAVES;
    const float* Y = (const float*)(F.ws + WS_XB); const bf16* SV = (const bf16*)(F.ws + WS_SCAN) + (size_t)3 * M * RW; const bf16* SGG = (const bf16*)(F.ws + WS_SCAN) + (size_t)6 * M * RW;
    const float* bonus = (const float*)(F.ws + WS_BONUS); bf16* mix = (bf16*)(F.ws + WS_MIX);
    const float *gn_g = F.in[18], *gn_b = F.in[19];
    for (int m = gw; m < M; m += NGW) {
        for (int h = 0; h < NH; ++h) { const int c = h * HD + F.lane; const size_t o = (size_t)m * RW + c;
            const float y = Y[o]; const float mu = wave_sum(y) * (1.f / HD); const float d = y - mu; const float var = wave_sum(d * d) * (1.f / HD);
            const float yn = d * (1.f / sqrtf(var + GN_EPS)) * gn_g[c] + gn_b[c];
            const float val = (yn + bonus[(size_t)m * NH + h] * bf2f(SV[o])) * bf2f(SGG[o]);
            mix[(size_t)m * DM + AW + c] = (bf16)f2bf(val); }
    }
}

constexpr int AT_K = 0, AT_V = 16384, AT_WS = 32768, AT_GATE = 34816, AT_TAB = 51200, AT_OST = 52224, AT_BYTES = AT_OST + 8 * 4096;
__device__ __forceinline__ int rel_bucket_i(int d) {
    if (d < 16) return d;
    return 16 + (d >= 19) + (d >= 21) + (d >= 24) + (d >= 27) + (d >= 31) + (d >= 35) + (d >= 40) + (d >= 46) + (d >= 52) + (d >= 59) + (d >= 67) + (d >= 77) + (d >= 87) + (d >= 99) + (d >= 113);
}
__device__ __forceinline__ unsigned cvtpk(float lo, float hi) { typedef float f2 __attribute__((ext_vector_type(2))); typedef __bf16 b2 __attribute__((ext_vector_type(2))); f2 v = {lo, hi}; b2 b = __builtin_convertvector(v, b2); return __builtin_bit_cast(unsigned, b); }
__device__ __forceinline__ float swapmax(float m) { auto rr = __builtin_amdgcn_permlane32_swap(__float_as_uint(m), __float_as_uint(m), false, false); return fmaxf(__uint_as_float(rr[0]), __uint_as_float(rr[1])); }
__device__ __forceinline__ float swapsum(float m) { auto rr = __builtin_amdgcn_permlane32_swap(__float_as_uint(m), __float_as_uint(m), false, false); return __uint_as_float(rr[0]) + __uint_as_float(rr[1]); }

__device__ __forceinline__ void attn_unit(Frame& F, int b, int h, int qb) {
    const bf16* ub = (const bf16*)(F.ws + WS_BIG); const bf16* km = (const bf16*)(F.ws + WS_SMALL + SM_KMEAN); bf16* mix = (bf16*)(F.ws + WS_MIX);
    const float* rel_bias = F.in[8];
    LAS unsigned char* L = F.lds;
    const int lane = F.lane, wid = F.wave, r32 = lane & 31, hi = lane >> 5;
    const size_t mb = (size_t)b * SEQ;
    const int q0 = qb * 256;
    LAS float* tab = (LAS float*)(L + AT_TAB);
    LAS float* wsf = (LAS float*)(L + AT_WS) + wid * 64;
    constexpr float C2 = 0.125f * LOG2E;
    if (F.tid < 129) tab[F.tid] = rel_bias[rel_bucket_i(F.tid) * NH + h] * LOG2E;
    bf16x8 qr[4];
    { const bf16* Qw = ub + (mb + q0 + wid * 32 + r32) * INP + UQ + h * HD;
#pragma unroll
      for (int d0 = 0; d0 < 4; ++d0) qr[d0] = *(const GAS bf16x8*)(Qw + d0 * 16 + hi * 8); }
    unsigned sel = 0u;
    if (qb > 0) {
        f32x16 g = {};
        const bf16* kmp = km + ((size_t)(b * NH + h) * 16 + (r32 & 15)) * HD;
#pragma unroll
        for (int d0 = 0; d0 < 4; ++d0) { const bf16x8 kf = *(const GAS bf16x8*)(kmp + d0 * 16 + hi * 8); g = __builtin_amdgcn_mfma_f32_32x32x16_bf16(kf, qr[d0], g, 0, 0, 0); }
        LAS float* gs = (LAS float*)(L + AT_GATE) + wid * 512;
#pragma unroll
        for (int r = 0; r < 8; ++r) gs[r32 * 16 + crow(r, hi)] = g[r];
        LDS_WAIT(); asm volatile("" ::: "memory");
        float gv[16];
#pragma unroll
        for (int i = 0; i < 4; ++i) { const f32x4 t = *(const LAS f32x4*)(gs + r32 * 16 + 4 * i); gv[4 * i] = t[0]; gv[4 * i + 1] = t[1]; gv[4 * i + 2] = t[2]; gv[4 * i + 3] = t[3]; }
#pragma unroll
        for (int pass = 0; pass < 3; ++pass) { float best = -INFINITY; int bi = -1;
#pragma unroll
            for (int n = 0; n < 16; ++n) { const bool ok = (n < qb) && !((sel >> n) & 1u) && (gv[n] > best); if (ok) { best = gv[n]; bi = n; } }
            if (bi >= 0) sel |= 1u << bi; }
    }
    const bf16* ksrc = ub + (mb + lane) * INP + UK + h * HD + wid * 8;
    const bf16* vsrc = ub + (mb + 16 * (wid & 3) + (lane >> 2)) * INP + UV + h * HD + (wid >> 2) * 32 + (lane & 3) * 8;
    const int stoff = wid * 1024 + lane * 16;
    const int NTILE = 4 * (qb + 1);
    v4u kreg, vreg;
    kreg = *(const GAS v4u*)(ksrc); vreg = *(const GAS v4u*)(vsrc);
    __syncthreads();
    *(LAS v4u*)(L + AT_K + stoff) = kreg; *(LAS v4u*)(L + AT_V + stoff) = vreg;
    __syncthreads();
    float mrun = -INFINITY, lrun = 0.f; f32x16 o[2]; o[0] = f32x16{}; o[1] = f32x16{};
    const float c31 = tab[128];
    for (int jt = 0; jt < NTILE; ++jt) {
        const int cur = jt & 1;
        if (jt + 1 < NTILE) { kreg = *(const GAS v4u*)(ksrc + (size_t)(jt + 1) * 64 * INP); vreg = *(const GAS v4u*)(vsrc + (size_t)(jt + 1) * 64 * INP); }
        const int n = jt >> 2;
        const int dbase = 256 * (qb - n) + 32 * wid - 64 * (jt & 3);
        const bool lane_ok = (n == qb) || ((sel >> n) & 1u);
        const bool wave_live = (dbase + 31 >= 0) && __any(lane_ok);
        if (wave_live) {
            f32x16 p0 = {}, p1 = {};
            const LAS unsigned char* kb = L + AT_K + cur * 8192 + hi * 1024 + r32 * 16;
#pragma unroll
            for (int d0 = 0; d0 < 4; ++d0) { const bf16x8 b0 = *(const LAS bf16x8*)(kb + d0 * 2048); const bf16x8 b1 = *(const LAS bf16x8*)(kb + d0 * 2048 + 512);
                p0 = __builtin_amdgcn_mfma_f32_32x32x16_bf16(b0, qr[d0], p0, 0, 0, 0); p1 = __builtin_amdgcn_mfma_f32_32x32x16_bf16(b1, qr[d0], p1, 0, 0, 0); }
            const bool far = (dbase - 63 >= 128);
            const int dl = dbase + r32;
            if (far) {
#pragma unroll
                for (int r = 0; r < 16; ++r) { p0[r] = lane_ok ? p0[r] * C2 + c31 : -INFINITY; p1[r] = lane_ok ? p1[r] * C2 + c31 : -INFINITY; }
            } else {
#pragma unroll
                for (int r = 0; r < 16; ++r) { const int d0_ = dl - crow(r, hi), d1_ = d0_ - 32;
                    const float b0 = tab[min(max(d0_, 0), 128)], b1 = tab[min(max(d1_, 0), 128)];
                    p0[r] = (lane_ok && d0_ >= 0) ? p0[r] * C2 + b0 : -INFINITY; p1[r] = (lane_ok && d1_ >= 0) ? p1[r] * C2 + b1 : -INFINITY; }
            }
            float rm = fmaxf(p0[0], p1[0]);
#pragma unroll
            for (int r = 1; r < 16; ++r) rm = fmaxf(rm, fmaxf(p0[r], p1[r]));
            rm = swapmax(rm);
            const float mnew = fmaxf(mrun, rm);
            const float msafe = (mnew == -INFINITY) ? 0.f : mnew;
            const float alpha = __builtin_amdgcn_exp2f(mrun - msafe);
            mrun = mnew;
            float ps = 0.f;
#pragma unroll
            for (int r = 0; r < 16; ++r) { p0[r] = __builtin_amdgcn_exp2f(p0[r] - msafe); p1[r] = __builtin_amdgcn_exp2f(p1[r] - msafe); ps += p0[r] + p1[r]; }
            lrun = lrun * alpha + ps;
            if (__any(alpha != 1.f)) {
                if (hi == 0) wsf[r32] = alpha;
                LDS_WAIT(); asm volatile("" ::: "memory");
#pragma unroll
                for (int r = 0; r < 16; ++r) { const float f = wsf[crow(r, hi)]; o[0][r] *= f; o[1][r] *= f; }
                asm volatile("" ::: "memory");
            }
            v4u pw[4];
            pw[0] = (v4u){cvtpk(p0[0], p0[1]), cvtpk(p0[2], p0[3]), cvtpk(p0[4], p0[5]), cvtpk(p0[6], p0[7])};
            pw[1] = (v4u){cvtpk(p0[8], p0[9]), cvtpk(p0[10], p0[11]), cvtpk(p0[12], p0[13]), cvtpk(p0[14], p0[15])};
            pw[2] = (v4u){cvtpk(p1[0], p1[1]), cvtpk(p1[2], p1[3]), cvtpk(p1[4], p1[5]), cvtpk(p1[6], p1[7])};
            pw[3] = (v4u){cvtpk(p1[8], p1[9]), cvtpk(p1[10], p1[11]), cvtpk(p1[12], p1[13]), cvtpk(p1[14], p1[15])};
            const LAS unsigned char* vb = L + AT_V + cur * 8192 + ((lane >> 4) & 1) * 32 + (lane & 3) * 8 + (4 * hi + ((lane & 15) >> 2)) * 64;
#pragma unroll
            for (int d0 = 0; d0 < 2; ++d0)
#pragma unroll
                for (int ks = 0; ks < 4; ++ks) { const s16x4 lo = vtr(vb + d0 * 4096 + ks * 1024), hh = vtr(vb + d0 * 4096 + ks * 1024 + 512);
                    const bf16x8 vf = (bf16x8){lo[0], lo[1], lo[2], lo[3], hh[0], hh[1], hh[2], hh[3]};
                    o[d0] = __builtin_amdgcn_mfma_f32_32x32x16_bf16(__builtin_bit_cast(bf16x8, pw[ks]), vf, o[d0], 0, 0, 0); }
        }
        if (jt + 1 < NTILE) { *(LAS v4u*)(L + AT_K + (cur ^ 1) * 8192 + stoff) = kreg; *(LAS v4u*)(L + AT_V + (cur ^ 1) * 8192 + stoff) = vreg; }
        __syncthreads();
    }
    lrun = swapsum(lrun);
    if (hi == 0) wsf[32 + r32] = lrun;
    LDS_WAIT(); asm volatile("" ::: "memory");
    LAS bf16* stg = (LAS bf16*)(L + AT_OST) + wid * 2048;
#pragma unroll
    for (int r = 0; r < 16; ++r) { const int orow = crow(r, hi); const float rl = 1.f / wsf[32 + orow];
        stg[orow * 64 + r32] = (bf16)f2bf(o[0][r] * rl); stg[orow * 64 + 32 + r32] = (bf16)f2bf(o[1][r] * rl); }
    LDS_WAIT(); asm volatile("" ::: "memory");
    bf16* Ow = mix + (mb + q0 + wid * 32) * DM + h * HD;
#pragma unroll
    for (int i = 0; i < 4; ++i) { const int row = i * 8 + (lane >> 3), ch = lane & 7; const v4u v = *(const LAS v4u*)(stg + row * 64 + ch * 8); *(GAS v4u*)(Ow + (size_t)row * DM + ch * 8) = v; }
}

__device__ __forceinline__ void attn_queue(Frame& F, unsigned* head) {
    volatile LAS unsigned* slot = (volatile LAS unsigned*)(F.lds + MISC_OFF + 64);
    for (;;) {
        __syncthreads();
        if (F.tid == 0) *slot = __hip_atomic_fetch_add(head, 1u, __ATOMIC_RELAXED, __HIP_MEMORY_SCOPE_AGENT);
        __syncthreads();
        const unsigned u = *slot;
        if (u >= 512u) break;
        const int bh = (int)(u & 31u), qb = 15 - (int)(u >> 5);
        attn_unit(F, bh >> 4, bh & 15, qb);
    }
}

#ifndef REP_PHASE
#define REP_PHASE -1
#endif
#ifndef REP_EXTRA
#define REP_EXTRA 1
#endif
#ifndef MK_PER_PHASE
#define MK_PER_PHASE 0
#endif
constexpr int NPHASE = 16;
__global__ void __launch_bounds__(NT, 2) hymba_fwd(Args args) {
    extern __shared__ __attribute__((aligned(16))) unsigned char lds[];
    Frame F;
    F.lds = (LAS unsigned char*)lds;
    F.tid = threadIdx.x; F.lane = F.tid & 63; F.wave = __builtin_amdgcn_readfirstlane(F.tid >> 6);
    F.G = gridDim.x; F.bid = blockIdx.x; F.in = args.in; F.hz = args.out; F.ws = args.ws;
    volatile LAS unsigned* MISC = (volatile LAS unsigned*)(F.lds + MISC_OFF);
    for (int u = F.tid; u < (LDS_BYTES - LDSCTL_OFF) / 4; u += NT) ((LAS unsigned*)(F.lds + LDSCTL_OFF))[u] = 0u;
    __syncthreads();
    gu32* ctl = (gu32*)(F.ws + WS_CTL);
    XcdBarrier bar; bar.bar = (unsigned*)(ctl + CW_BAR); bar.x = 0; bar.st = nullptr;
    if (!MK_PER_PHASE) bar = xcd_barrier_post((unsigned*)(ctl + CW_BAR), MISC + 8);
    const int lo = args.ph_lo, hi = args.ph_hi;
#define IN(k) (lo <= (k) && (k) < hi)
#define SEAM(k) do { if (IN(k) && IN((k) + 1)) xcd_barrier(bar); } while (0)
    bf16* const Wgu = (bf16*)(F.ws + WS_WGU); bf16* const Wd = (bf16*)(F.ws + WS_WD); bf16* const Win = (bf16*)(F.ws + WS_WIN); bf16* const Wout = (bf16*)(F.ws + WS_WOUT);
    bf16* const Wpg = (bf16*)(F.ws + WS_WPG); bf16* const Wpu = (bf16*)(F.ws + WS_WPU);
    bf16* const XB = (bf16*)(F.ws + WS_XB); bf16* const BIG = (bf16*)(F.ws + WS_BIG); bf16* const MIX = (bf16*)(F.ws + WS_MIX); bf16* const EB = (bf16*)(F.ws + WS_SCAN); bf16* const PB = (bf16*)(F.ws + WS_PB);

    if (IN(0)) {
        int base = 0;
        ffn_weights(F, 2, 3, 4, base);
        transpose_job(F, F.in[7], DM, DM, INC, Win, DM, 0, base);
        transpose_job(F, F.in[20], DM, DM, DM, Wout, DM, 0, base);
        transpose_job(F, F.in[29], DM, DM, DM, Wpg, DM, 0, base);
        transpose_job(F, F.in[28], PLE, PLE, DM, Wpu, PLE, 0, base);
        transpose_job(F, F.in[11], 64, 64, RW, (bf16*)(F.ws + WS_SMALL + SM_W2T), 64, 0, base);
        transpose_job(F, F.in[13], 64, 64, RW, (bf16*)(F.ws + WS_SMALL + SM_A2T), 64, 0, base);
        transpose_job(F, F.in[14], 160, 192, RW, (bf16*)(F.ws + WS_SMALL + SM_G2T), 192, 0, base);
        convert_bf16(F, F.in[0], XB, (size_t)M * DM);
        convert_bf16(F, F.in[1], PB, (size_t)M * PLE);
    }
    SEAM(0);
    if (IN(1)) { pg8::Gemm g{XB, Wgu, M, NGU, DM}; pg8::StaticOrder S; S.init(M, NGU, F.G, F.bid); pg8::EpiSwiGLU E{BIG, DFF};
        pg8::gemm_phase<pg8::EpiSwiGLU, pg8::StaticOrder, true, true>(F.lds, g, S, E); }
    SEAM(1);
    if (IN(2)) { pg8::Gemm g{BIG, Wd, M, DM, DFF}; pg8::StaticOrder S; S.init(M, DM, F.G, F.bid); pg8::EpiResid E{F.in[0], F.hz, DM, ALPHA, 0.5f};
        pg8::gemm_phase<pg8::EpiResid, pg8::StaticOrder, true, true>(F.lds, g, S, E); }
    SEAM(2);
    if (IN(3)) ln_phase<true>(F, F.hz, F.in[5], F.in[6], XB);
    SEAM(3);
    if (IN(4)) { pg8::Gemm g{XB, Win, M, INP, DM}; pg8::StaticOrder S; S.init(M, INP, F.G, F.bid); pg8::EpiBf16<0> E{BIG, INP, nullptr, 0, 0, 1.f};
        pg8::gemm_phase<pg8::EpiBf16<0>, pg8::StaticOrder, true, true>(F.lds, g, S, E); }
    SEAM(4);
    if (IN(5)) { kmean_tasks(F); for (int t = F.bid; t < M / 32; t += F.G) prep_tile(F, t); }
    SEAM(5);
    if (IN(6)) for (int u = F.bid; u < BATCH * NH * 64; u += F.G) chunk_prepass(F, u);
    SEAM(6);
    if (IN(7)) {
        for (int t = F.bid; t < BATCH * NH; t += F.G) chunk_scan(F, t);
        attn_queue(F, (unsigned*)(ctl + CW_QUEUE));
    }
    SEAM(7);
    if (MK_PER_PHASE && lo == 20) for (int t = F.bid; t < BATCH * NH; t += F.G) chunk_scan(F, t);
    if (MK_PER_PHASE && lo == 21) attn_queue(F, (unsigned*)(ctl + CW_QUEUE) + 64);
    if (IN(8)) { rw_finalize(F); int base = 0; ffn_weights(F, 23, 24, 25, base); }
    SEAM(8);
    if (IN(9)) { { pg8::Gemm g{MIX, Wout, M, DM, DM}; pg8::StaticOrder S; S.init(M, DM, F.G, F.bid); pg8::EpiResid E{F.hz, F.hz, DM, ALPHA, 1.0f};
          pg8::gemm_phase<pg8::EpiResid, pg8::StaticOrder, true, true>(F.lds, g, S, E); }
        { pg8::Gemm g{PB, Wpu, M, DM, PLE}; pg8::StaticOrder S; S.init(M, DM, F.G, F.bid); pg8::EpiBf16<0> E{EB, DM, nullptr, 0, 0, 1.f};
          pg8::gemm_phase<pg8::EpiBf16<0>, pg8::StaticOrder, true, true>(F.lds, g, S, E); } }
    SEAM(9);
    if (IN(10)) ln_phase<true>(F, F.hz, F.in[21], F.in[22], XB);
    SEAM(10);
    if (IN(11)) { pg8::Gemm g{XB, Wgu, M, NGU, DM}; pg8::StaticOrder S; S.init(M, NGU, F.G, F.bid); pg8::EpiSwiGLU E{BIG, DFF};
        pg8::gemm_phase<pg8::EpiSwiGLU, pg8::StaticOrder, true, true>(F.lds, g, S, E); }
    SEAM(11);
    if (IN(12)) { pg8::Gemm g{BIG, Wd, M, DM, DFF}; pg8::StaticOrder S; S.init(M, DM, F.G, F.bid); pg8::EpiResid E{F.hz, F.hz, DM, ALPHA, 0.5f};
        pg8::gemm_phase<pg8::EpiResid, pg8::StaticOrder, true, true>(F.lds, g, S, E); }
    SEAM(12);
    if (IN(13)) ln_phase<true>(F, F.hz, F.in[26], F.in[27], XB);
    SEAM(13);
    if (IN(14)) { pg8::Gemm g{XB, Wpg, M, DM, DM}; pg8::StaticOrder S; S.init(M, DM, F.G, F.bid); pg8::EpiPle E{F.hz, F.hz, EB, F.in[30], DM, ALPHA};
        pg8::gemm_phase<pg8::EpiPle, pg8::StaticOrder, true, true>(F.lds, g, S, E); }
    SEAM(14);
    if (IN(15)) {
        if (!MK_PER_PHASE && xb_ld((unsigned*)(ctl + CW_BAR) + XB_TMO) != 0u) {
            const float q = __builtin_nanf(""); for (size_t i = (size_t)F.bid * NT + F.tid; i < (size_t)M * DM; i += (size_t)F.G * NT) F.hz[i] = q;
        } else ln_phase<false>(F, F.hz, F.in[31], F.in[32], nullptr);
    }
#undef IN
#undef SEAM
}

extern "C" void kernel_launch(void* const* d_in, const int* in_sizes, int n_in, void* d_out, int out_size, void* d_ws, size_t ws_size, hipStream_t stream) {
    static int grid = 0;
    if (grid == 0) {
        if (n_in != 33 || out_size != M * DM || ws_size < WS_END) { fprintf(stderr, "kernel_launch: unexpected problem (n_in %d out %d ws %zu, need %zu); nothing launched\n", n_in, out_size, ws_size, (size_t)WS_END); grid = -1; return; }
        int dev = 0, cus = 0;
        if (hipGetDevice(&dev) != hipSuccess || hipDeviceGetAttribute(&cus, hipDeviceAttributeMultiprocessorCount, dev) != hipSuccess) { grid = -1; return; }
        if (hipFuncSetAttribute((const void*)hymba_fwd, hipFuncAttributeMaxDynamicSharedMemorySize, LDS_BYTES) != hipSuccess) { fprintf(stderr, "kernel_launch: hipFuncSetAttribute failed\n"); grid = -1; return; }
        grid = cus > 0 ? cus : 256;
        fprintf(stderr, "kernel_launch: grid %d, ws %zu\n", grid, ws_size);
    }
    if (grid < 0) return;
    (void)hipMemsetAsync((char*)d_ws + WS_CTL, 0, CTL_ZERO_BYTES, stream);
    Args a{};
    for (int i = 0; i < 33; ++i) a.in[i] = (const float*)d_in[i];
    a.out = (float*)d_out; a.ws = (unsigned char*)d_ws;
#if MK_PER_PHASE
    for (int p = 0; p < NPHASE; ++p) { a.ph_lo = p; a.ph_hi = p + 1; const int reps = (p == REP_PHASE) ? 1 + REP_EXTRA : 1;
        for (int r = 0; r < reps; ++r) hipLaunchKernelGGL(hymba_fwd, dim3(grid), dim3(NT), LDS_BYTES, stream, a);
        if (p == 7 && REP_PHASE >= 20) { a.ph_lo = REP_PHASE; a.ph_hi = REP_PHASE + 1; hipLaunchKernelGGL(hymba_fwd, dim3(grid), dim3(NT), LDS_BYTES, stream, a); } }
#else
    a.ph_lo = 0; a.ph_hi = NPHASE;
    hipLaunchKernelGGL(hymba_fwd, dim3(grid), dim3(NT), LDS_BYTES, stream, a);
#endif
}
```

Measured before the change: 1.994 ms.

## Fuse LayerNorms into GEMM epilogues via row stats and folded LN weights

```diff
diff --git a/kernel.hip b/kernel.hip
--- a/kernel.hip
+++ b/kernel.hip
@@ -126,6 +126,126 @@
                         for (int i = 0; i < 4; ++i) o[i] = bs[i] * alpha + sigmoid_f(a[i]) * ev[i];
                         *(f32x4*)(out + off + bj * HALF + n * 16) = o; }
                 if (m & 1) asm volatile("" ::: "memory"); }
+    }
+};
+
+struct RowStats { const float* st; float inv_n, eps;
+    __device__ __forceinline__ void get(int row, float& mu, float& rstd) const { const float s = st[2 * row], q = st[2 * row + 1]; mu = s * inv_n; const float var = q * inv_n - mu * mu; rstd = __builtin_amdgcn_rsqf(fmaxf(var, 0.f) + eps); } };
+template <bool LNB>
+struct EpiResidLN {
+    static constexpr bool PERM = false, AFTER_DRAIN = false;
+    const float* base; float* out; bf16_t* zb; int ldc; float alpha, s; RowStats bst; const float* bg; const float* bb; float* stats_out;
+    __device__ __forceinline__ void operator()(const f32x4 (&acc)[2][2][4][2], const Unit& u, int wr, int wc, int fr, int fq) const {
+        typedef unsigned u32x2v __attribute__((ext_vector_type(2)));
+        const int col0 = u.pn * BM + wc * 32 + 4 * fq;
+#pragma unroll
+        for (int ai = 0; ai < 2; ++ai)
+#pragma unroll
+            for (int m = 0; m < 4; ++m) { const int row = u.pm * BM + ai * HALF + wr * 64 + m * 16 + fr; const size_t off = (size_t)row * ldc + col0;
+                float mu = 0.f, rstd = 1.f; if (LNB) bst.get(row, mu, rstd);
+                float rs = 0.f, rq = 0.f;
+#pragma unroll
+                for (int bj = 0; bj < 2; ++bj)
+#pragma unroll
+                    for (int n = 0; n < 2; ++n) { f32x4 bs = *(const f32x4*)(base + off + bj * HALF + n * 16);
+                        if (LNB) bs = (bs - mu) * rstd * *(const f32x4*)(bg + col0 + bj * HALF + n * 16) + *(const f32x4*)(bb + col0 + bj * HALF + n * 16);
+                        const f32x4 o = bs * alpha + acc[ai][bj][m][n] * s;
+                        *(f32x4*)(out + off + bj * HALF + n * 16) = o;
+                        u32x2v w; w.x = cvt_pk_bf16(o[0], o[1]); w.y = cvt_pk_bf16(o[2], o[3]); *(u32x2v*)(zb + off + bj * HALF + n * 16) = w;
+                        rs += (o[0] + o[1]) + (o[2] + o[3]); rq += (o[0] * o[0] + o[1] * o[1]) + (o[2] * o[2] + o[3] * o[3]); }
+                rs += __shfl_xor(rs, 16); rq += __shfl_xor(rq, 16); rs += __shfl_xor(rs, 32); rq += __shfl_xor(rq, 32);
+                if (fq == 0) { atomicAdd(stats_out + 2 * row, rs); atomicAdd(stats_out + 2 * row + 1, rq); }
+                asm volatile("" ::: "memory"); }
+    }
+};
+struct EpiBf16LN {
+    static constexpr bool PERM = true, AFTER_DRAIN = false;
+    bf16_t* O; int ldc; RowStats st; const float* c1; const float* c2;
+    __device__ __forceinline__ void operator()(const f32x4 (&acc)[2][2][4][2], const Unit& u, int wr, int wc, int fr, int fq) const {
+        const int row0 = u.pm * BM + wr * 64 + fr; const int col0 = u.pn * BM + wc * 32 + 8 * fq;
+#pragma unroll
+        for (int ai = 0; ai < 2; ++ai)
+#pragma unroll
+            for (int m = 0; m < 4; ++m) { const int row = row0 + ai * HALF + m * 16; bf16_t* rowp = O + (size_t)row * ldc + col0;
+                float mu, rstd; st.get(row, mu, rstd); const float rm = rstd * mu;
+#pragma unroll
+                for (int bj = 0; bj < 2; ++bj) { const float* c1p = c1 + col0 + bj * HALF; const float* c2p = c2 + col0 + bj * HALF;
+                    const f32x4 v0 = acc[ai][bj][m][0] * rstd - *(const f32x4*)(c1p) * rm + *(const f32x4*)(c2p), v1 = acc[ai][bj][m][1] * rstd - *(const f32x4*)(c1p + 4) * rm + *(const f32x4*)(c2p + 4);
+                    u32x4 w; w.x = cvt_pk_bf16(v0[0], v0[1]); w.y = cvt_pk_bf16(v0[2], v0[3]); w.z = cvt_pk_bf16(v1[0], v1[1]); w.w = cvt_pk_bf16(v1[2], v1[3]);
+                    *(u32x4*)(rowp + bj * HALF) = w; }
+                asm volatile("" ::: "memory"); }
+    }
+};
+struct EpiSwiGLULN {
+    static constexpr bool PERM = true, AFTER_DRAIN = false;
+    bf16_t* O; int ldc; RowStats st; const float* c1; const float* c2;
+    __device__ __forceinline__ void operator()(const f32x4 (&acc)[2][2][4][2], const Unit& u, int wr, int wc, int fr, int fq) const {
+        const int row0 = u.pm * BM + wr * 64 + fr; const int col0 = u.pn * HALF + wc * 32 + 8 * fq; const int ci = u.pn * BM + wc * 32 + 8 * fq;
+#pragma unroll
+        for (int ai = 0; ai < 2; ++ai)
+#pragma unroll
+            for (int m = 0; m < 4; ++m) { const int row = row0 + ai * HALF + m * 16; bf16_t* rowp = O + (size_t)row * ldc + col0;
+                float mu, rstd; st.get(row, mu, rstd); const float rm = rstd * mu;
+                const f32x4 g0 = acc[ai][0][m][0] * rstd - *(const f32x4*)(c1 + ci) * rm + *(const f32x4*)(c2 + ci), g1 = acc[ai][0][m][1] * rstd - *(const f32x4*)(c1 + ci + 4) * rm + *(const f32x4*)(c2 + ci + 4);
+                const f32x4 u0 = acc[ai][1][m][0] * rstd - *(const f32x4*)(c1 + ci + HALF) * rm + *(const f32x4*)(c2 + ci + HALF), u1 = acc[ai][1][m][1] * rstd - *(const f32x4*)(c1 + ci + HALF + 4) * rm + *(const f32x4*)(c2 + ci + HALF + 4);
+                f32x4 h0, h1;
+#pragma unroll
+                for (int i = 0; i < 4; ++i) { h0[i] = g0[i] * sigmoid_f(g0[i]) * u0[i]; h1[i] = g1[i] * sigmoid_f(g1[i]) * u1[i]; }
+                u32x4 w; w.x = cvt_pk_bf16(h0[0], h0[1]); w.y = cvt_pk_bf16(h0[2], h0[3]); w.z = cvt_pk_bf16(h1[0], h1[1]); w.w = cvt_pk_bf16(h1[2], h1[3]);
+                *(u32x4*)rowp = w; asm volatile("" ::: "memory"); }
+    }
+};
+struct EpiPleLN {
+    static constexpr bool PERM = false, AFTER_DRAIN = false;
+    const float* base; float* out; const bf16_t* e; const float* bias; int ldc; float alpha; RowStats st; const float* bg; const float* bb; const float* c1; const float* c2;
+    __device__ __forceinline__ void operator()(const f32x4 (&acc)[2][2][4][2], const Unit& u, int wr, int wc, int fr, int fq) const {
+        typedef unsigned u32x2v __attribute__((ext_vector_type(2)));
+        const int col0 = u.pn * BM + wc * 32 + 4 * fq;
+#pragma unroll
+        for (int bj = 0; bj < 2; ++bj)
+#pragma unroll
+            for (int n = 0; n < 2; ++n) { const int cc = col0 + bj * HALF + n * 16;
+                const f32x4 bv = *(const f32x4*)(bias + cc), gv = *(const f32x4*)(bg + cc), bbv = *(const f32x4*)(bb + cc), c1v = *(const f32x4*)(c1 + cc), c2v = *(const f32x4*)(c2 + cc);
+#pragma unroll
+                for (int ai = 0; ai < 2; ++ai)
+#pragma unroll
+                    for (int m = 0; m < 4; ++m) { const int row = u.pm * BM + ai * HALF + wr * 64 + m * 16 + fr; const size_t off = (size_t)row * ldc + cc;
+                        float mu, rstd; st.get(row, mu, rstd); const float rm = rstd * mu;
+                        const f32x4 bs = (*(const f32x4*)(base + off) - mu) * rstd * gv + bbv;
+                        const u32x2v ew = *(const u32x2v*)(e + off);
+                        f32x4 ev; ev[0] = __uint_as_float(ew.x << 16); ev[1] = __uint_as_float(ew.x & 0xffff0000u); ev[2] = __uint_as_float(ew.y << 16); ev[3] = __uint_as_float(ew.y & 0xffff0000u);
+                        const f32x4 a = acc[ai][bj][m][n] * rstd - c1v * rm + c2v + bv; f32x4 o;
+#pragma unroll
+                        for (int i = 0; i < 4; ++i) o[i] = bs[i] * alpha + sigmoid_f(a[i]) * ev[i];
+                        *(f32x4*)(out + off) = o; }
+                asm volatile("" ::: "memory"); }
+    }
+};
+
+struct EpiResidLNip {
+    static constexpr bool PERM = false, AFTER_DRAIN = false;
+    float* io; bf16_t* zb; float* st; const float* gb; int ldc, nrows; float alpha, s, inv_n, eps;
+    __device__ __forceinline__ void operator()(const f32x4 (&acc)[2][2][4][2], const Unit& u, int wr, int wc, int fr, int fq) const {
+        typedef unsigned u32x2v __attribute__((ext_vector_type(2)));
+        const int col0 = u.pn * BM + wc * 32 + 4 * fq;
+#pragma unroll
+        for (int ai = 0; ai < 2; ++ai)
+#pragma unroll
+            for (int m = 0; m < 4; ++m) { const int row = u.pm * BM + ai * HALF + wr * 64 + m * 16 + fr; const size_t off = (size_t)row * ldc + col0;
+                const float sm = st[2 * row], sq = st[2 * row + 1]; const float mu = sm * inv_n; const float rstd = __builtin_amdgcn_rsqf(fmaxf(sq * inv_n - mu * mu, 0.f) + eps);
+                float rs = 0.f, rq = 0.f;
+#pragma unroll
+                for (int bj = 0; bj < 2; ++bj)
+#pragma unroll
+                    for (int n = 0; n < 2; ++n) { const int cc = col0 + bj * HALF + n * 16; f32x4 bs = *(const f32x4*)(io + off + bj * HALF + n * 16);
+                        bs = (bs - mu) * rstd * *(const f32x4*)(gb + cc) + *(const f32x4*)(gb + ldc + cc);
+                        const f32x4 o = bs * alpha + acc[ai][bj][m][n] * s;
+                        *(f32x4*)(io + off + bj * HALF + n * 16) = o;
+                        u32x2v w; w.x = cvt_pk_bf16(o[0], o[1]); w.y = cvt_pk_bf16(o[2], o[3]); *(u32x2v*)(zb + off + bj * HALF + n * 16) = w;
+                        rs += (o[0] + o[1]) + (o[2] + o[3]); rq += (o[0] * o[0] + o[1] * o[1]) + (o[2] * o[2] + o[3] * o[3]); }
+                rs += __shfl_xor(rs, 16); rq += __shfl_xor(rq, 16); rs += __shfl_xor(rs, 32); rq += __shfl_xor(rq, 32);
+                if (fq == 0) { atomicAdd(st + 2 * nrows + 2 * row, rs); atomicAdd(st + 2 * nrows + 2 * row + 1, rq); }
+                asm volatile("" ::: "memory"); }
     }
 };
 template <class Epi, class Sched, bool ALIGN_EPI = false, bool SP2 = false>
@@ -278,6 +398,8 @@
 constexpr size_t WS_BONUS = 1 * MiB;
 static_assert(SM_G2T + 1024 * 192 * 2 <= SM_KMEAN && SM_KMEAN + 2 * 16 * 16 * 64 * 2 <= MiB, "small map");
 constexpr int CW_TMO = 0, CW_BAR = 4096, CW_QUEUE = 8192;
+constexpr size_t WS_STATS = 65536, WS_CVEC = 262144, WS_GB = 425984;
+static_assert(WS_STATS + 3 * 2 * (size_t)M * 4 <= WS_CVEC && WS_CVEC + 2 * (size_t)(INP + NGU + DM) * 4 <= CTL_ZERO_BYTES, "control region map");
 
 constexpr int RING_BYTES = 131072;
 constexpr int LDSCTL_OFF = RING_BYTES, MISC_OFF = LDSCTL_OFF + 320;
@@ -376,24 +498,43 @@
     for (int o = 1; o < 64; o <<= 1) v += __shfl_xor(v, o);
     return v;
 }
+__device__ __forceinline__ unsigned cvtpk(float lo, float hi) { typedef float f2 __attribute__((ext_vector_type(2))); typedef __bf16 b2 __attribute__((ext_vector_type(2))); f2 v = {lo, hi}; b2 b = __builtin_convertvector(v, b2); return __builtin_bit_cast(unsigned, b); }
+__device__ __forceinline__ float swapmax(float m) { auto rr = __builtin_amdgcn_permlane32_swap(__float_as_uint(m), __float_as_uint(m), false, false); return fmaxf(__uint_as_float(rr[0]), __uint_as_float(rr[1])); }
+__device__ __forceinline__ float swapsum(float m) { auto rr = __builtin_amdgcn_permlane32_swap(__float_as_uint(m), __float_as_uint(m), false, false); return __uint_as_float(rr[0]) + __uint_as_float(rr[1]); }
 
 struct TrItem { f32x4 v[8]; };
 __device__ __forceinline__ void tr_load(TrItem& T, const float* W, int Kvalid, int N, int k0, int n0, int lane) {
 #pragma unroll
     for (int i = 0; i < 8; ++i) { const int kk = (lane >> 3) + 8 * i; T.v[i] = (f32x4){0.f, 0.f, 0.f, 0.f}; if (k0 + kk < Kvalid) T.v[i] = *(const GAS f32x4*)(W + (size_t)(k0 + kk) * N + n0 + 4 * (lane & 7)); }
 }
-__device__ __forceinline__ void tr_store(const TrItem& T, bf16* WT, int ldo, int orow0, LAS float* scr, int k0, int lane) {
+template <bool LNF>
+__device__ __forceinline__ void tr_store(const TrItem& T, bf16* WT, int ldo, int orow0, LAS float* scr, int k0, int lane, const float* gk, const float* bk, float* c1, float* c2) {
 #pragma unroll
     for (int i = 0; i < 8; ++i) { const int kk = (lane >> 3) + 8 * i; LAS float* d = scr + kk * 33 + 4 * (lane & 7); d[0] = T.v[i][0]; d[1] = T.v[i][1]; d[2] = T.v[i][2]; d[3] = T.v[i][3]; }
     LDS_WAIT(); asm volatile("" ::: "memory");
     const int c = lane & 7;
+    float gg[8], bb[8];
+    if (LNF) { const f32x4 g0 = *(const GAS f32x4*)(gk + k0 + 8 * c), g1 = *(const GAS f32x4*)(gk + k0 + 8 * c + 4), b0 = *(const GAS f32x4*)(bk + k0 + 8 * c), b1 = *(const GAS f32x4*)(bk + k0 + 8 * c + 4);
+#pragma unroll
+        for (int i = 0; i < 4; ++i) { gg[i] = g0[i]; gg[4 + i] = g1[i]; bb[i] = b0[i]; bb[4 + i] = b1[i]; } }
 #pragma unroll
     for (int j = 0; j < 4; ++j) { const int n = (lane >> 3) + 8 * j; const LAS float* s = scr + (8 * c) * 33 + n;
-        v4u o; o.x = pk2(s[0 * 33], s[1 * 33]); o.y = pk2(s[2 * 33], s[3 * 33]); o.z = pk2(s[4 * 33], s[5 * 33]); o.w = pk2(s[6 * 33], s[7 * 33]);
-        *(GAS v4u*)(WT + (size_t)(orow0 + n) * ldo + k0 + 8 * c) = o; }
+        float w[8];
+#pragma unroll
+        for (int i = 0; i < 8; ++i) w[i] = s[i * 33];
+        float s1 = 0.f, s2 = 0.f;
+        if (LNF) {
+#pragma unroll
+            for (int i = 0; i < 8; ++i) { s2 += bb[i] * w[i]; w[i] *= gg[i]; } }
+        v4u o; o.x = pk2(w[0], w[1]); o.y = pk2(w[2], w[3]); o.z = pk2(w[4], w[5]); o.w = pk2(w[6], w[7]);
+        *(GAS v4u*)(WT + (size_t)(orow0 + n) * ldo + k0 + 8 * c) = o;
+        if (LNF) { s1 = (bflo(o.x) + bfhi(o.x)) + (bflo(o.y) + bfhi(o.y)) + (bflo(o.z) + bfhi(o.z)) + (bflo(o.w) + bfhi(o.w));
+            s1 += __shfl_xor(s1, 1); s2 += __shfl_xor(s2, 1); s1 += __shfl_xor(s1, 2); s2 += __shfl_xor(s2, 2); s1 += __shfl_xor(s1, 4); s2 += __shfl_xor(s2, 4);
+            if (c == 0) { atomicAdd(c1 + orow0 + n, s1); atomicAdd(c2 + orow0 + n, s2); } } }
     LDS_WAIT(); asm volatile("" ::: "memory");
 }
-__device__ __forceinline__ void transpose_job(Frame& F, const float* W, int Kvalid, int Kpad, int N, bf16* WT, int ldo, int mode, int& base) {
+template <bool LNF = false>
+__device__ __forceinline__ void transpose_job(Frame& F, const float* W, int Kvalid, int Kpad, int N, bf16* WT, int ldo, int mode, int& base, const float* gk = nullptr, const float* bk = nullptr, float* c1 = nullptr, float* c2 = nullptr) {
     LAS float* scr = (LAS float*)(F.lds + F.wave * 16384);
     const int gw = F.bid * NWAVES + F.wave, NGW = F.G * NWAVES;
     const int nblk = N / 32, items = (Kpad / 64) * nblk;
@@ -404,10 +545,10 @@
     if (it < items) { TR_DECODE(it, k0, n0, orow); (void)orow; tr_load(A, W, Kvalid, N, k0, n0, F.lane); }
     while (it < items) {
         { const int nx = it + NGW; if (nx < items) { TR_DECODE(nx, k1, n1, orow1); (void)orow1; tr_load(B, W, Kvalid, N, k1, n1, F.lane); }
-          TR_DECODE(it, k0, n0, orow); (void)n0; tr_store(A, WT, ldo, orow, scr, k0, F.lane); it = nx; }
+          TR_DECODE(it, k0, n0, orow); (void)n0; tr_store<LNF>(A, WT, ldo, orow, scr, k0, F.lane, gk, bk, c1, c2); it = nx; }
         if (it >= items) break;
         { const int nx = it + NGW; if (nx < items) { TR_DECODE(nx, k1, n1, orow1); (void)orow1; tr_load(A, W, Kvalid, N, k1, n1, F.lane); }
-          TR_DECODE(it, k0, n0, orow); (void)n0; tr_store(B, WT, ldo, orow, scr, k0, F.lane); it = nx; }
+          TR_DECODE(it, k0, n0, orow); (void)n0; tr_store<LNF>(B, WT, ldo, orow, scr, k0, F.lane, gk, bk, c1, c2); it = nx; }
     }
 #undef TR_DECODE
     base += items;
@@ -420,10 +561,11 @@
 #pragma unroll
         for (int u = 0; u < 4; ++u) if (i + u * NGT < n8) { v4u o; o.x = pk2(a[u][0], a[u][1]); o.y = pk2(a[u][2], a[u][3]); o.z = pk2(b[u][0], b[u][1]); o.w = pk2(b[u][2], b[u][3]); *(GAS v4u*)(dst + (i + u * NGT) * 8) = o; } }
 }
-__device__ __forceinline__ void ffn_weights(Frame& F, int gi, int ui, int di, int& base) {
-    transpose_job(F, F.in[gi], DM, DM, DFF, (bf16*)(F.ws + WS_WGU), DM, 1, base);
-    transpose_job(F, F.in[ui], DM, DM, DFF, (bf16*)(F.ws + WS_WGU), DM, 2, base);
-    transpose_job(F, F.in[di], DFF, DFF, DM, (bf16*)(F.ws + WS_WD), DFF, 0, base);
+template <bool LNF>
+__device__ __forceinline__ void ffn_weights(Frame& F, int gi, int ui, int di, int& base, const float* gk = nullptr, const float* bk = nullptr, float* c1 = nullptr, float* c2 = nullptr) {
+    transpose_job<LNF>(F, F.in[gi], DM, DM, DFF, (bf16*)(F.ws + WS_WGU), DM, 1, base, gk, bk, c1, c2);
+    transpose_job<LNF>(F, F.in[ui], DM, DM, DFF, (bf16*)(F.ws + WS_WGU), DM, 2, base, gk, bk, c1, c2);
+    transpose_job<false>(F, F.in[di], DFF, DFF, DM, (bf16*)(F.ws + WS_WD), DFF, 0, base);
 }
 
 template <bool WRITE_BF16>
@@ -457,14 +599,27 @@
 }
 __device__ __forceinline__ void kmean_tasks(Frame& F) {
     const bf16* ub = (const bf16*)(F.ws + WS_BIG); bf16* km = (bf16*)(F.ws + WS_SMALL + SM_KMEAN);
-    const int gw = F.bid * NWAVES + F.wave, NGW = F.G * NWAVES;
-    for (int task = gw; task < BATCH * 16 * NH; task += NGW) {
+    if (F.wave >= 2) return;
+    for (int task = F.bid * 2 + F.wave; task < BATCH * 16 * NH; task += F.G * 2) {
         const int b = task >> 8, blk = (task >> 4) & 15, h = task & 15;
-        const bf16* p = ub + (size_t)(b * SEQ + blk * 256) * INP + UK + h * HD + F.lane;
-        float s0 = 0.f, s1 = 0.f, s2 = 0.f, s3 = 0.f;
-#pragma unroll 4
-        for (int i = 0; i < 256; i += 4) { s0 += bf2f(p[(size_t)i * INP]); s1 += bf2f(p[(size_t)(i + 1) * INP]); s2 += bf2f(p[(size_t)(i + 2) * INP]); s3 += bf2f(p[(size_t)(i + 3) * INP]); }
-        km[((b * NH + h) * 16 + blk) * HD + F.lane] = (bf16)f2bf(((s0 + s1) + (s2 + s3)) * (1.f / 256.f));
+        const int par = F.lane >> 5, dp = F.lane & 31;
+        const GAS unsigned* p = (const GAS unsigned*)(ub + (size_t)(b * SEQ + blk * 256 + par) * INP + UK + h * HD) + dp;
+        float lo[16], hi_[16];
+#pragma unroll
+        for (int u = 0; u < 16; ++u) { lo[u] = 0.f; hi_[u] = 0.f; }
+#pragma unroll 1
+        for (int i = 0; i < 128; i += 16) {
+            unsigned wv[16];
+#pragma unroll
+            for (int u = 0; u < 16; ++u) wv[u] = p[(size_t)(2 * (i + u)) * (INP / 2)];
+#pragma unroll
+            for (int u = 0; u < 16; ++u) { lo[u] += bflo(wv[u]); hi_[u] += bfhi(wv[u]); }
+        }
+        float sl = 0.f, sh = 0.f;
+#pragma unroll
+        for (int u = 0; u < 16; ++u) { sl += lo[u]; sh += hi_[u]; }
+        sl += __shfl_xor(sl, 32); sh += __shfl_xor(sh, 32);
+        if (par == 0) *(GAS unsigned*)(km + ((b * NH + h) * 16 + blk) * HD + 2 * dp) = pk2(sl * (1.f / 256.f), sh * (1.f / 256.f));
     }
 }
 __device__ __forceinline__ void shifted4(const bf16* ucol  , bool first_is_seq_start, float mix, float (&o)[4]) {
@@ -586,26 +741,141 @@
     for (int g = 0; g < 4; ++g) { v2u w; w.x = pk2(v[4 * g], v[4 * g + 1]); w.y = pk2(v[4 * g + 2], v[4 * g + 3]);
         *(GAS v2u*)(G + (size_t)(c0 + r32) * 64 + r0 + 8 * g + 4 * hi) = w; }
 }
+constexpr int RAW_R = C_AT, RAW_K = C_BT, RAW_V = C_KT, RAW_E = C_RT, RAW_KK = C_BP, RAW_BB = C_KP, RAW_KP = C_VV, ACT_W = C_Q0, ACT_A = C_Q1, ACT_G = C_X0;
+constexpr int GPITCH = 400, C_PART = C_SMALL + 2048 + 256;
+static_assert(64 * GPITCH <= 3 * CMB, "gate activations fit three slots");
+constexpr size_t VG_UNIT = 16384, VG_VS = 0, VG_GG = 8192;
+#define LBAR() do { asm volatile("s_waitcnt lgkmcnt(0)" ::: "memory"); __builtin_amdgcn_s_barrier(); asm volatile("" ::: "memory"); } while (0)
+#ifndef DUP_U1
+#define DUP_U1 1
+#endif
+#ifndef DUP_U2
+#define DUP_U2 1
+#endif
+#ifndef DUP_S1
+#define DUP_S1 1
+#endif
+#ifndef DUP_S3
+#define DUP_S3 1
+#endif
+#ifndef DUP_S4
+#define DUP_S4 1
+#endif
+#ifndef DUP_S5
+#define DUP_S5 1
+#endif
 __device__ __forceinline__ void chunk_prepass(Frame& F, int unit) {
     const int bh = unit >> 6, c = unit & 63, b = bh >> 4, h = bh & 15;
     const size_t m0 = (size_t)b * SEQ + (size_t)c * 64;
-    const bf16* SR = (const bf16*)(F.ws + WS_SCAN);
+    const bf16* ub = (const bf16*)(F.ws + WS_BIG);
     LAS unsigned char* L = F.lds;
-    LAS float* totals = (LAS float*)(L + C_SMALL); LAS float* gend = totals + 512;
+    LAS float* totals = (LAS float*)(L + C_SMALL); LAS float* gend = totals + 512; LAS float* part = (LAS float*)(L + C_PART);
     bf16* CH = (bf16*)(F.ws + WS_WGU + (size_t)unit * CH_UNIT);
+    bf16* VG = (bf16*)(F.ws + WS_SCAN + (size_t)unit * VG_UNIT);
     const int lane = F.lane, w = F.wave, r32 = lane & 31, hi = lane >> 5;
+    const float* shift_mix = F.in[9];
+_Pragma("unroll 1") for (int rep_ = 0; rep_ < DUP_U1; ++rep_)
+    {
+        const int p = F.tid & 31, t16 = F.tid >> 5;
+        const GAS unsigned* ubase = (const GAS unsigned*)(ub + m0 * INP + UR);
+        const int prev0 = (c == 0) ? 0 : -(INP / 2);
+        unsigned cu[4][3], pv[4][3];
+#pragma unroll
+        for (int pass = 0; pass < 4; ++pass) { const int t = t16 + 16 * pass; const int ro = t * (INP / 2), rp = (t == 0) ? prev0 : ro - (INP / 2);
+#pragma unroll
+            for (int a = 0; a < 3; ++a) { const int co = (a * 1024 + h * HD) / 2 + p; cu[pass][a] = ubase[ro + co]; pv[pass][a] = ubase[rp + co]; } }
+        float mx[3][2];
+#pragma unroll
+        for (int a = 0; a < 3; ++a) { mx[a][0] = shift_mix[a * 1024 + h * HD + 2 * p]; mx[a][1] = shift_mix[a * 1024 + h * HD + 2 * p + 1]; }
+#pragma unroll 1
+        for (int half = 0; half < 2; ++half) {
+            unsigned cl[9], pl[9];
+#pragma unroll
+            for (int n = 0; n < 9; ++n) { const int idx = F.tid + NT * (9 * half + n), t = idx / 144, pp = idx - 144 * t; const int ro = t * (INP / 2), rp = (t == 0) ? prev0 : ro - (INP / 2);
+                cl[n] = ubase[ro + 1536 + pp]; pl[n] = ubase[rp + 1536 + pp]; }
+            if (half == 0) {
+#pragma unroll
+                for (int pass = 0; pass < 4; ++pass) { const int t = t16 + 16 * pass; const bool first = (c == 0 && t == 0);
+#pragma unroll
+                    for (int a = 0; a < 3; ++a) { const unsigned cu_ = cu[pass][a], pv_ = first ? 0u : pv[pass][a];
+                        const float lo = bflo(cu_) + (bflo(pv_) - bflo(cu_)) * mx[a][0], hi_ = bfhi(cu_) + (bfhi(pv_) - bfhi(cu_)) * mx[a][1];
+                        *(LAS unsigned*)(L + (a == 0 ? RAW_R : a == 1 ? RAW_K : RAW_V) * CMB + t * CP + p * 4) = cvtpk(lo, hi_); } } }
+#pragma unroll
+            for (int n = 0; n < 9; ++n) { const int idx = F.tid + NT * (9 * half + n), t = idx / 144, pp = idx - 144 * t; const bool first = (c == 0 && t == 0);
+                const unsigned cu_ = cl[n], pv_ = first ? 0u : pl[n];
+                const float m0_ = shift_mix[3072 + 2 * pp], m1_ = shift_mix[3072 + 2 * pp + 1];
+                float lo = bflo(cu_) + (bflo(pv_) - bflo(cu_)) * m0_, hi_ = bfhi(cu_) + (bfhi(pv_) - bfhi(cu_)) * m1_;
+                if (pp < 32) { lo = 1.f - 2.f / (__expf(2.f * lo) + 1.f); hi_ = 1.f - 2.f / (__expf(2.f * hi_) + 1.f); *(LAS unsigned*)(L + ACT_W * CMB + t * CP + pp * 4) = cvtpk(lo, hi_); }
+                else if (pp < 64) *(LAS unsigned*)(L + ACT_A * CMB + t * CP + (pp - 32) * 4) = cvtpk(lo, hi_);
+                else { lo = 1.f / (1.f + __expf(-lo)); hi_ = 1.f / (1.f + __expf(-hi_)); *(LAS unsigned*)(L + ACT_G * CMB + t * GPITCH + (pp - 64) * 4) = cvtpk(lo, hi_); } }
+        }
+        for (int idx = F.tid; idx < 64 * 16; idx += NT) *(LAS unsigned*)(L + ACT_G * CMB + (idx >> 4) * GPITCH + (80 + (idx & 15)) * 4) = 0u;
+        LBAR();
+    }
+_Pragma("unroll 1") for (int rep_ = 0; rep_ < DUP_U2; ++rep_)
+    {
+        const int tr = (w >> 1) & 1, tc = w & 1, t = 32 * tc + r32;
+        const bf16* w2t = (const bf16*)(F.ws + WS_SMALL + SM_W2T); const bf16* a2t = (const bf16*)(F.ws + WS_SMALL + SM_A2T); const bf16* g2t = (const bf16*)(F.ws + WS_SMALL + SM_G2T);
+        float a_[16], kq_[16];
+        if (w < 4) {
+            f32x16 accW = {}, accA = {};
+#pragma unroll
+            for (int ks = 0; ks < 4; ++ks) { const bf16x8 bw = *(const LAS bf16x8*)(L + ACT_W * CMB + t * CP + (16 * ks + 8 * hi) * 2), ba = *(const LAS bf16x8*)(L + ACT_A * CMB + t * CP + (16 * ks + 8 * hi) * 2);
+                const bf16x8 aw = *(const GAS bf16x8*)(w2t + (h * HD + 32 * tr + r32) * 64 + 16 * ks + 8 * hi), aa = *(const GAS bf16x8*)(a2t + (h * HD + 32 * tr + r32) * 64 + 16 * ks + 8 * hi);
+                accW = __builtin_amdgcn_mfma_f32_32x32x16_bf16(aw, bw, accW, 0, 0, 0); accA = __builtin_amdgcn_mfma_f32_32x32x16_bf16(aa, ba, accA, 0, 0, 0); }
+            const float *w0 = F.in[10], *a0 = F.in[12], *k_k = F.in[15], *k_a = F.in[16], *r_k = F.in[17];
+            float n2 = 0.f, bon = 0.f;
+#pragma unroll
+            for (int g = 0; g < 4; ++g) { const int jb = 32 * tr + 8 * g + 4 * hi;
+                const v2u rw_ = *(const LAS v2u*)(L + RAW_R * CMB + t * CP + jb * 2), kw_ = *(const LAS v2u*)(L + RAW_K * CMB + t * CP + jb * 2);
+                const float rr[4] = {bflo(rw_.x), bfhi(rw_.x), bflo(rw_.y), bfhi(rw_.y)}, kr[4] = {bflo(kw_.x), bfhi(kw_.x), bflo(kw_.y), bfhi(kw_.y)};
+                const f32x4 w0v = *(const GAS f32x4*)(w0 + h * HD + jb), a0v = *(const GAS f32x4*)(a0 + h * HD + jb), kkv = *(const GAS f32x4*)(k_k + h * HD + jb), kav = *(const GAS f32x4*)(k_a + h * HD + jb), rkv = *(const GAS f32x4*)(r_k + h * HD + jb);
+                float e4[4], kp4[4];
+#pragma unroll
+                for (int i = 0; i < 4; ++i) { const int r = 4 * g + i;
+                    const float a = 1.f / (1.f + __expf(-(a0v[i] + accA[r])));
+                    const float x = -(w0v[i] + accW[r]); const float sp = fmaxf(x, 0.f) + __logf(1.f + __expf(-fabsf(x)));
+                    e4[i] = __expf(-sp - 0.5f);
+                    const float kq = kr[i] * kkv[i]; kp4[i] = kr[i] * (1.f + (a - 1.f) * kav[i]);
+                    n2 += kq * kq; bon += rr[i] * kp4[i] * rkv[i]; a_[r] = a; kq_[r] = kq; }
+                v2u ew, kw2; ew.x = cvtpk(e4[0], e4[1]); ew.y = cvtpk(e4[2], e4[3]); kw2.x = cvtpk(kp4[0], kp4[1]); kw2.y = cvtpk(kp4[2], kp4[3]);
+                *(LAS v2u*)(L + RAW_E * CMB + t * CP + jb * 2) = ew; *(LAS v2u*)(L + RAW_KP * CMB + t * CP + jb * 2) = kw2; }
+            n2 = swapsum(n2); bon = swapsum(bon);
+            if (hi == 0) { part[tr * 64 + t] = n2; part[128 + tr * 64 + t] = bon; }
+        } else {
+            f32x16 accG = {};
+#pragma unroll
+            for (int ks = 0; ks < 12; ++ks) { const bf16x8 bg = *(const LAS bf16x8*)(L + ACT_G * CMB + t * GPITCH + (16 * ks + 8 * hi) * 2);
+                const bf16x8 ag = *(const GAS bf16x8*)(g2t + (h * HD + 32 * tr + r32) * 192 + 16 * ks + 8 * hi);
+                accG = __builtin_amdgcn_mfma_f32_32x32x16_bf16(ag, bg, accG, 0, 0, 0); }
+            tile_store_glb_t(VG + VG_GG / 2, 32 * tr, 32 * tc, accG, lane);
+        }
+        LBAR();
+        if (w < 4) {
+            const float n2t = part[t] + part[64 + t], bont = part[128 + t] + part[192 + t];
+            const float inv = 1.f / fmaxf(sqrtf(n2t), 1e-12f);
+            if (tr == 0 && hi == 0) ((float*)(F.ws + WS_BONUS))[(m0 + t) * NH + h] = bont;
+#pragma unroll
+            for (int g = 0; g < 4; ++g) { const int jb = 32 * tr + 8 * g + 4 * hi; float kk4[4], bb4[4];
+#pragma unroll
+                for (int i = 0; i < 4; ++i) { kk4[i] = kq_[4 * g + i] * inv; bb4[i] = kk4[i] * a_[4 * g + i]; }
+                v2u kw_, bw_; kw_.x = cvtpk(kk4[0], kk4[1]); kw_.y = cvtpk(kk4[2], kk4[3]); bw_.x = cvtpk(bb4[0], bb4[1]); bw_.y = cvtpk(bb4[2], bb4[3]);
+                *(LAS v2u*)(L + RAW_KK * CMB + t * CP + jb * 2) = kw_; *(LAS v2u*)(L + RAW_BB * CMB + t * CP + jb * 2) = bw_; }
+        }
+        LBAR();
+    }
     {
         const int j = F.tid & 63, tg = F.tid >> 6;
         float r_[8], e_[8], kp_[8], v_[8], kk_[8], bb_[8];
 #pragma unroll
-        for (int i = 0; i < 8; ++i) { const size_t o = (m0 + 8 * tg + i) * RW + h * HD + j;
-            r_[i] = bf2f(SR[o]); e_[i] = bf2f(SR[(size_t)M * RW + o]); kp_[i] = bf2f(SR[(size_t)2 * M * RW + o]); v_[i] = bf2f(SR[(size_t)3 * M * RW + o]);
-            kk_[i] = bf2f(SR[(size_t)4 * M * RW + o]); bb_[i] = bf2f(SR[(size_t)5 * M * RW + o]); }
+        for (int i = 0; i < 8; ++i) { const int o = (8 * tg + i) * CP + j * 2;
+            r_[i] = bf2f(*(const LAS bf16*)(L + RAW_R * CMB + o)); e_[i] = bf2f(*(const LAS bf16*)(L + RAW_E * CMB + o)); kp_[i] = bf2f(*(const LAS bf16*)(L + RAW_KP * CMB + o));
+            v_[i] = bf2f(*(const LAS bf16*)(L + RAW_V * CMB + o)); kk_[i] = bf2f(*(const LAS bf16*)(L + RAW_KK * CMB + o)); bb_[i] = bf2f(*(const LAS bf16*)(L + RAW_BB * CMB + o)); }
         float cs[8]; cs[0] = e_[0];
 #pragma unroll
         for (int i = 1; i < 8; ++i) cs[i] = cs[i - 1] + e_[i];
         totals[tg * 64 + j] = cs[7];
-        __syncthreads();
+        LBAR();
         float pre = 0.f, tot = 0.f;
 #pragma unroll
         for (int g = 0; g < 8; ++g) { const float t_ = totals[g * 64 + j]; tot += t_; if (g < tg) pre += t_; }
@@ -621,9 +891,11 @@
             *(LAS bf16*)(L + C_BP * CMB + o) = (bf16)f2bf(bb_[i] * gE);
             *(LAS bf16*)(L + C_KP * CMB + o) = (bf16)f2bf(kp_[i] * gE);
             *(LAS bf16*)(L + C_VV * CMB + o) = (bf16)f2bf(v_[i]);
-            *(LAS bf16*)(L + C_X0 * CMB + o) = (t == j) ? (bf16)0x3f80 : (bf16)0; }
-        __syncthreads();
-    }
+            *(LAS bf16*)(L + C_X0 * CMB + o) = (t == j) ? (bf16)0x3f80 : (bf16)0;
+            VG[VG_VS / 2 + t * 64 + j] = (bf16)f2bf(v_[i]); }
+        LBAR();
+    }
+_Pragma("unroll 1") for (int rep_ = 0; rep_ < DUP_S1; ++rep_)
     {
         const int p = w >> 1, tr = w & 1;
         const LAS unsigned char* A = L + ((p & 1) ? C_KT : C_BT) * CMB; const LAS unsigned char* B = L + ((p >> 1) ? C_RT : C_AT) * CMB;
@@ -634,7 +906,7 @@
 #pragma unroll
                 for (int r = 0; r < 16; ++r) { const int s_ = 32 * tr + crow(r, hi), t_ = 32 * tc + r32; const bool keep = (p < 2) ? (s_ < t_) : (s_ <= t_); acc[r] = keep ? acc[r] : 0.f; } }
             tile_store_lds(Z, 32 * tr, 32 * tc, acc, lane); }
-        __syncthreads();
+        LBAR();
     }
     {
         const int tr = (w >> 1) & 1, tc = w & 1; f32x16 xacc = {};
@@ -649,15 +921,17 @@
                 tile_store_lds(Xn, 32 * tr, 32 * tc, xacc, lane); }
             else if (k < 5) { f32x16 q = {}; if (tr <= tc) q = tile_mm<false, true>(Qc, 32 * tr, Qc, 32 * tc, q, lane);
                 tile_store_lds(Qn, 32 * tr, 32 * tc, q, lane); }
-            __syncthreads();
+            LBAR();
         }
     }
+_Pragma("unroll 1") for (int rep_ = 0; rep_ < DUP_S3; ++rep_)
     {
         const int tr = (w >> 1) & 1, tc = w & 1; f32x16 acc = {};
         if (w < 4) { acc = tile_mm<true, true>(L + C_AT * CMB, 32 * tr, L + C_X0 * CMB, 32 * tc, acc, lane); tile_store_lds(L + C_BT * CMB, 32 * tr, 32 * tc, acc, lane); }
         else { if (tr <= tc) acc = tile_mm<false, true>(L + C_AK * CMB, 32 * tr, L + C_X0 * CMB, 32 * tc, acc, lane); tile_store_lds(L + C_KT * CMB, 32 * tr, 32 * tc, acc, lane); }
-        __syncthreads();
-    }
+        LBAR();
+    }
+_Pragma("unroll 1") for (int rep_ = 0; rep_ < DUP_S4; ++rep_)
     {
         const int p = w >> 1, tr = w & 1;
         const LAS unsigned char* A = L + ((p & 1) ? C_KT : C_BT) * CMB; const LAS unsigned char* B = L + ((p >> 1) ? C_BR : C_BP) * CMB;
@@ -682,13 +956,14 @@
                 for (int r = 0; r < 16; ++r) acc[r] += bf2f(*(const LAS bf16*)(L + C_KR * CMB + (32 * tr + crow(r, hi)) * CP + (32 * tc + r32) * 2));
                 tile_store_lds(L + C_Q1 * CMB, 32 * tr, 32 * tc, acc, lane);
             } }
-        __syncthreads();
-    }
+        LBAR();
+    }
+_Pragma("unroll 1") for (int rep_ = 0; rep_ < DUP_S5; ++rep_)
     {
         const int tr = (w >> 1) & 1, tc = w & 1; f32x16 acc = {};
         acc = tile_mm<true, true>(L + C_VV * CMB, 32 * tr, L + ((w < 4) ? C_Q0 : C_Q1) * CMB, 32 * tc, acc, lane);
         tile_store_glb_t(CH + ((w < 4) ? CH_HT : CH_YV) / 2, 32 * tr, 32 * tc, acc, lane);
-        __syncthreads();
+        LBAR();
     }
 }
 __device__ __forceinline__ void chunk_scan(Frame& F, int bh) {
@@ -728,14 +1003,15 @@
 }
 __device__ __forceinline__ void rw_finalize(Frame& F) {
     const int gw = F.bid * NWAVES + F.wave, NGW = F.G * NWAVES;
-    const float* Y = (const float*)(F.ws + WS_XB); const bf16* SV = (const bf16*)(F.ws + WS_SCAN) + (size_t)3 * M * RW; const bf16* SGG = (const bf16*)(F.ws + WS_SCAN) + (size_t)6 * M * RW;
+    const float* Y = (const float*)(F.ws + WS_XB); const bf16* VGb = (const bf16*)(F.ws + WS_SCAN);
     const float* bonus = (const float*)(F.ws + WS_BONUS); bf16* mix = (bf16*)(F.ws + WS_MIX);
     const float *gn_g = F.in[18], *gn_b = F.in[19];
-    for (int m = gw; m < M; m += NGW) {
+    for (int m = gw; m < M; m += NGW) { const int b = m / SEQ, ts = m % SEQ;
         for (int h = 0; h < NH; ++h) { const int c = h * HD + F.lane; const size_t o = (size_t)m * RW + c;
+            const bf16* vg = VGb + ((size_t)((b * NH + h) * 64 + (ts >> 6)) * VG_UNIT) / 2 + (ts & 63) * 64 + F.lane;
             const float y = Y[o]; const float mu = wave_sum(y) * (1.f / HD); const float d = y - mu; const float var = wave_sum(d * d) * (1.f / HD);
             const float yn = d * (1.f / sqrtf(var + GN_EPS)) * gn_g[c] + gn_b[c];
-            const float val = (yn + bonus[(size_t)m * NH + h] * bf2f(SV[o])) * bf2f(SGG[o]);
+            const float val = (yn + bonus[(size_t)m * NH + h] * bf2f(vg[VG_VS / 2])) * bf2f(vg[VG_GG / 2]);
             mix[(size_t)m * DM + AW + c] = (bf16)f2bf(val); }
     }
 }
@@ -745,9 +1021,6 @@
     if (d < 16) return d;
     return 16 + (d >= 19) + (d >= 21) + (d >= 24) + (d >= 27) + (d >= 31) + (d >= 35) + (d >= 40) + (d >= 46) + (d >= 52) + (d >= 59) + (d >= 67) + (d >= 77) + (d >= 87) + (d >= 99) + (d >= 113);
 }
-__device__ __forceinline__ unsigned cvtpk(float lo, float hi) { typedef float f2 __attribute__((ext_vector_type(2))); typedef __bf16 b2 __attribute__((ext_vector_type(2))); f2 v = {lo, hi}; b2 b = __builtin_convertvector(v, b2); return __builtin_bit_cast(unsigned, b); }
-__device__ __forceinline__ float swapmax(float m) { auto rr = __builtin_amdgcn_permlane32_swap(__float_as_uint(m), __float_as_uint(m), false, false); return fmaxf(__uint_as_float(rr[0]), __uint_as_float(rr[1])); }
-__device__ __forceinline__ float swapsum(float m) { auto rr = __builtin_amdgcn_permlane32_swap(__float_as_uint(m), __float_as_uint(m), false, false); return __uint_as_float(rr[0]) + __uint_as_float(rr[1]); }
 
 __device__ __forceinline__ void attn_unit(Frame& F, int b, int h, int qb) {
     const bf16* ub = (const bf16*)(F.ws + WS_BIG); const bf16* km = (const bf16*)(F.ws + WS_SMALL + SM_KMEAN); bf16* mix = (bf16*)(F.ws + WS_MIX);
@@ -888,7 +1161,7 @@
 #ifndef MK_PER_PHASE
 #define MK_PER_PHASE 0
 #endif
-constexpr int NPHASE = 16;
+constexpr int NPHASE = 12;
 __global__ void __launch_bounds__(NT, 2) hymba_fwd(Args args) {
     extern __shared__ __attribute__((aligned(16))) unsigned char lds[];
     Frame F;
@@ -908,63 +1181,66 @@
     bf16* const Wpg = (bf16*)(F.ws + WS_WPG); bf16* const Wpu = (bf16*)(F.ws + WS_WPU);
     bf16* const XB = (bf16*)(F.ws + WS_XB); bf16* const BIG = (bf16*)(F.ws + WS_BIG); bf16* const MIX = (bf16*)(F.ws + WS_MIX); bf16* const EB = (bf16*)(F.ws + WS_SCAN); bf16* const PB = (bf16*)(F.ws + WS_PB);
 
+    float* const stats1 = (float*)(F.ws + WS_STATS); float* const stats2 = stats1 + 2 * M; float* const stats3 = stats2 + 2 * M;
+    float* const gb1 = (float*)(F.ws + WS_GB); float* const gb2 = gb1 + 2 * DM;
+    float* const c1_in = (float*)(F.ws + WS_CVEC); float* const c2_in = c1_in + INP; float* const c1_gu = c2_in + INP; float* const c2_gu = c1_gu + NGU; float* const c1_pg = c2_gu + NGU; float* const c2_pg = c1_pg + DM;
     if (IN(0)) {
         int base = 0;
-        ffn_weights(F, 2, 3, 4, base);
-        transpose_job(F, F.in[7], DM, DM, INC, Win, DM, 0, base);
-        transpose_job(F, F.in[20], DM, DM, DM, Wout, DM, 0, base);
-        transpose_job(F, F.in[29], DM, DM, DM, Wpg, DM, 0, base);
-        transpose_job(F, F.in[28], PLE, PLE, DM, Wpu, PLE, 0, base);
-        transpose_job(F, F.in[11], 64, 64, RW, (bf16*)(F.ws + WS_SMALL + SM_W2T), 64, 0, base);
-        transpose_job(F, F.in[13], 64, 64, RW, (bf16*)(F.ws + WS_SMALL + SM_A2T), 64, 0, base);
-        transpose_job(F, F.in[14], 160, 192, RW, (bf16*)(F.ws + WS_SMALL + SM_G2T), 192, 0, base);
+        ffn_weights<false>(F, 2, 3, 4, base);
+        transpose_job<true>(F, F.in[7], DM, DM, INC, Win, DM, 0, base, F.in[5], F.in[6], c1_in, c2_in);
+        transpose_job<false>(F, F.in[20], DM, DM, DM, Wout, DM, 0, base);
+        transpose_job<true>(F, F.in[29], DM, DM, DM, Wpg, DM, 0, base, F.in[26], F.in[27], c1_pg, c2_pg);
+        transpose_job<false>(F, F.in[28], PLE, PLE, DM, Wpu, PLE, 0, base);
+        transpose_job<false>(F, F.in[11], 64, 64, RW, (bf16*)(F.ws + WS_SMALL + SM_W2T), 64, 0, base);
+        transpose_job<false>(F, F.in[13], 64, 64, RW, (bf16*)(F.ws + WS_SMALL + SM_A2T), 64, 0, base);
+        transpose_job<false>(F, F.in[14], 160, 192, RW, (bf16*)(F.ws + WS_SMALL + SM_G2T), 192, 0, base);
         convert_bf16(F, F.in[0], XB, (size_t)M * DM);
         convert_bf16(F, F.in[1], PB, (size_t)M * PLE);
+        if (F.bid == 0) for (int i = F.tid; i < DM; i += NT) { gb1[i] = F.in[5][i]; gb1[DM + i] = F.in[6][i]; gb2[i] = F.in[21][i]; gb2[DM + i] = F.in[22][i]; }
     }
     SEAM(0);
     if (IN(1)) { pg8::Gemm g{XB, Wgu, M, NGU, DM}; pg8::StaticOrder S; S.init(M, NGU, F.G, F.bid); pg8::EpiSwiGLU E{BIG, DFF};
         pg8::gemm_phase<pg8::EpiSwiGLU, pg8::StaticOrder, true, true>(F.lds, g, S, E); }
     SEAM(1);
-    if (IN(2)) { pg8::Gemm g{BIG, Wd, M, DM, DFF}; pg8::StaticOrder S; S.init(M, DM, F.G, F.bid); pg8::EpiResid E{F.in[0], F.hz, DM, ALPHA, 0.5f};
-        pg8::gemm_phase<pg8::EpiResid, pg8::StaticOrder, true, true>(F.lds, g, S, E); }
+    if (IN(2)) { pg8::Gemm g{BIG, Wd, M, DM, DFF}; pg8::StaticOrder S; S.init(M, DM, F.G, F.bid);
+        pg8::EpiResidLN<false> E{F.in[0], F.hz, XB, DM, ALPHA, 0.5f, pg8::RowStats{nullptr, 0.f, 0.f}, nullptr, nullptr, stats1};
+        pg8::gemm_phase<pg8::EpiResidLN<false>, pg8::StaticOrder, true, true>(F.lds, g, S, E); }
     SEAM(2);
-    if (IN(3)) ln_phase<true>(F, F.hz, F.in[5], F.in[6], XB);
+    if (IN(3)) { pg8::Gemm g{XB, Win, M, INP, DM}; pg8::StaticOrder S; S.init(M, INP, F.G, F.bid); pg8::EpiBf16LN E{BIG, INP, pg8::RowStats{stats1, 1.f / DM, LN_EPS}, c1_in, c2_in};
+        pg8::gemm_phase<pg8::EpiBf16LN, pg8::StaticOrder, true, true>(F.lds, g, S, E); }
     SEAM(3);
-    if (IN(4)) { pg8::Gemm g{XB, Win, M, INP, DM}; pg8::StaticOrder S; S.init(M, INP, F.G, F.bid); pg8::EpiBf16<0> E{BIG, INP, nullptr, 0, 0, 1.f};
-        pg8::gemm_phase<pg8::EpiBf16<0>, pg8::StaticOrder, true, true>(F.lds, g, S, E); }
+#ifndef DUP4
+#define DUP4 1
+#endif
+    if (IN(4)) { kmean_tasks(F); __syncthreads();
+#pragma unroll 1
+        for (int rep_ = 0; rep_ < DUP4; ++rep_) for (int u = F.bid; u < BATCH * NH * 64; u += F.G) chunk_prepass(F, u); }
     SEAM(4);
-    if (IN(5)) { kmean_tasks(F); for (int t = F.bid; t < M / 32; t += F.G) prep_tile(F, t); }
-    SEAM(5);
-    if (IN(6)) for (int u = F.bid; u < BATCH * NH * 64; u += F.G) chunk_prepass(F, u);
-    SEAM(6);
-    if (IN(7)) {
+    if (IN(5)) {
         for (int t = F.bid; t < BATCH * NH; t += F.G) chunk_scan(F, t);
         attn_queue(F, (unsigned*)(ctl + CW_QUEUE));
     }
-    SEAM(7);
-    if (MK_PER_PHASE && lo == 20) for (int t = F.bid; t < BATCH * NH; t += F.G) chunk_scan(F, t);
-    if (MK_PER_PHASE && lo == 21) attn_queue(F, (unsigned*)(ctl + CW_QUEUE) + 64);
-    if (IN(8)) { rw_finalize(F); int base = 0; ffn_weights(F, 23, 24, 25, base); }
-    SEAM(8);
-    if (IN(9)) { { pg8::Gemm g{MIX, Wout, M, DM, DM}; pg8::StaticOrder S; S.init(M, DM, F.G, F.bid); pg8::EpiResid E{F.hz, F.hz, DM, ALPHA, 1.0f};
-          pg8::gemm_phase<pg8::EpiResid, pg8::StaticOrder, true, true>(F.lds, g, S, E); }
+    SEAM(5);
+    if (IN(6)) { rw_finalize(F); int base = 0; ffn_weights<true>(F, 23, 24, 25, base, F.in[21], F.in[22], c1_gu, c2_gu); }
+    SEAM(6);
+    if (IN(7)) { { pg8::Gemm g{MIX, Wout, M, DM, DM}; pg8::StaticOrder S; S.init(M, DM, F.G, F.bid);
+          pg8::EpiResidLNip E{F.hz, XB, stats1, gb1, DM, M, ALPHA, 1.0f, 1.f / DM, LN_EPS};
+          pg8::gemm_phase<pg8::EpiResidLNip, pg8::StaticOrder, true, true>(F.lds, g, S, E); }
         { pg8::Gemm g{PB, Wpu, M, DM, PLE}; pg8::StaticOrder S; S.init(M, DM, F.G, F.bid); pg8::EpiBf16<0> E{EB, DM, nullptr, 0, 0, 1.f};
           pg8::gemm_phase<pg8::EpiBf16<0>, pg8::StaticOrder, true, true>(F.lds, g, S, E); } }
+    SEAM(7);
+    if (IN(8)) { pg8::Gemm g{XB, Wgu, M, NGU, DM}; pg8::StaticOrder S; S.init(M, NGU, F.G, F.bid); pg8::EpiSwiGLULN E{BIG, DFF, pg8::RowStats{stats2, 1.f / DM, LN_EPS}, c1_gu, c2_gu};
+        pg8::gemm_phase<pg8::EpiSwiGLULN, pg8::StaticOrder, true, true>(F.lds, g, S, E); }
+    SEAM(8);
+    if (IN(9)) { pg8::Gemm g{BIG, Wd, M, DM, DFF}; pg8::StaticOrder S; S.init(M, DM, F.G, F.bid);
+        pg8::EpiResidLNip E{F.hz, XB, stats2, gb2, DM, M, ALPHA, 0.5f, 1.f / DM, LN_EPS};
+        pg8::gemm_phase<pg8::EpiResidLNip, pg8::StaticOrder, true, true>(F.lds, g, S, E); }
     SEAM(9);
-    if (IN(10)) ln_phase<true>(F, F.hz, F.in[21], F.in[22], XB);
+    if (IN(10)) { pg8::Gemm g{XB, Wpg, M, DM, DM}; pg8::StaticOrder S; S.init(M, DM, F.G, F.bid);
+        pg8::EpiPleLN E{F.hz, F.hz, EB, F.in[30], DM, ALPHA, pg8::RowStats{stats3, 1.f / DM, LN_EPS}, F.in[26], F.in[27], c1_pg, c2_pg};
+        pg8::gemm_phase<pg8::EpiPleLN, pg8::StaticOrder, true, true>(F.lds, g, S, E); }
     SEAM(10);
-    if (IN(11)) { pg8::Gemm g{XB, Wgu, M, NGU, DM}; pg8::StaticOrder S; S.init(M, NGU, F.G, F.bid); pg8::EpiSwiGLU E{BIG, DFF};
-        pg8::gemm_phase<pg8::EpiSwiGLU, pg8::StaticOrder, true, true>(F.lds, g, S, E); }
-    SEAM(11);
-    if (IN(12)) { pg8::Gemm g{BIG, Wd, M, DM, DFF}; pg8::StaticOrder S; S.init(M, DM, F.G, F.bid); pg8::EpiResid E{F.hz, F.hz, DM, ALPHA, 0.5f};
-        pg8::gemm_phase<pg8::EpiResid, pg8::StaticOrder, true, true>(F.lds, g, S, E); }
-    SEAM(12);
-    if (IN(13)) ln_phase<true>(F, F.hz, F.in[26], F.in[27], XB);
-    SEAM(13);
-    if (IN(14)) { pg8::Gemm g{XB, Wpg, M, DM, DM}; pg8::StaticOrder S; S.init(M, DM, F.G, F.bid); pg8::EpiPle E{F.hz, F.hz, EB, F.in[30], DM, ALPHA};
-        pg8::gemm_phase<pg8::EpiPle, pg8::StaticOrder, true, true>(F.lds, g, S, E); }
-    SEAM(14);
-    if (IN(15)) {
+    if (IN(11)) {
         if (!MK_PER_PHASE && xb_ld((unsigned*)(ctl + CW_BAR) + XB_TMO) != 0u) {
             const float q = __builtin_nanf(""); for (size_t i = (size_t)F.bid * NT + F.tid; i < (size_t)M * DM; i += (size_t)F.G * NT) F.hz[i] = q;
         } else ln_phase<false>(F, F.hz, F.in[31], F.in[32], nullptr);
@@ -991,7 +1267,7 @@
 #if MK_PER_PHASE
     for (int p = 0; p < NPHASE; ++p) { a.ph_lo = p; a.ph_hi = p + 1; const int reps = (p == REP_PHASE) ? 1 + REP_EXTRA : 1;
         for (int r = 0; r < reps; ++r) hipLaunchKernelGGL(hymba_fwd, dim3(grid), dim3(NT), LDS_BYTES, stream, a);
-        if (p == 7 && REP_PHASE >= 20) { a.ph_lo = REP_PHASE; a.ph_hi = REP_PHASE + 1; hipLaunchKernelGGL(hymba_fwd, dim3(grid), dim3(NT), LDS_BYTES, stream, a); } }
+        if (p == 5 && REP_PHASE >= 20) { a.ph_lo = REP_PHASE; a.ph_hi = REP_PHASE + 1; hipLaunchKernelGGL(hymba_fwd, dim3(grid), dim3(NT), LDS_BYTES, stream, a); } }
 #else
     a.ph_lo = 0; a.ph_hi = NPHASE;
     hipLaunchKernelGGL(hymba_fwd, dim3(grid), dim3(NT), LDS_BYTES, stream, a);
```

After: 1.989 ms. About the same (-0.3%).
